# Optimization experiments

Hardware: AMD Instinct MI355X
Metric: run time of the kernel (lower is better)

The kernel has to match this reference:

```python
"""One inference step of a hybrid decoder layer stack (DEPTH layers) serving two request groups with shared weights.

Per layer (pre-RMSNorm, plain residual adds):
  1. parallel head-group mixer: one combined input projection whose columns are partitioned into
     group A (Conformer convolution module, C_CONV channels) and group B (gated DeltaNet, DN_HEADS heads);
     both read the same normalised input; outputs are concatenated and sent through ONE output projection.
  2. memory cross-attention (MEM_HEADS heads) into N_MEM memory tokens.
  3. dense SwiGLU FFN.
Final RMSNorm.

Inputs:
  x_prompt (BATCH, SEQ, D_MODEL), x_sample (DEC_BATCH, DEC_SEQ, D_MODEL), mem_prompt (BATCH, N_MEM, D_MODEL)
  cache_conv        (DEPTH, DEC_BATCH, CONV_WIDTH-1, C_CONV)          last GLU rows for the width-31 depthwise conv
  state_short_conv  (DEPTH, DEC_BATCH, SHORT_CONV-1, QKV_COLS)        last pre-conv q/k/v rows of gated DeltaNet
  state_delta       (DEPTH, DEC_BATCH, DN_HEADS, DN_DK, DN_DV)        gated DeltaNet recurrent matrix
  cache_mem_k/v     (DEPTH, DEC_BATCH, N_MEM, MEM_HEADS, MEM_HD)      projected memory keys / values
  followed by the weights.
Output tuple:
  (y_prompt (BATCH, SEQ, D_MODEL), y_sample (DEC_BATCH, DEC_SEQ, D_MODEL),
   new_conv_p (DEPTH, BATCH, CONV_WIDTH-1, C_CONV), new_short_conv_p (DEPTH, BATCH, SHORT_CONV-1, QKV_COLS),
   new_delta_p (DEPTH, BATCH, DN_HEADS, DN_DK, DN_DV), mem_k_p (DEPTH, BATCH, N_MEM, MEM_HEADS, MEM_HD),
   mem_v_p (DEPTH, BATCH, N_MEM, MEM_HEADS, MEM_HD),
   new_conv_s (DEPTH, DEC_BATCH, CONV_WIDTH-1, C_CONV), new_short_conv_s (DEPTH, DEC_BATCH, SHORT_CONV-1, QKV_COLS),
   new_delta_s (DEPTH, DEC_BATCH, DN_HEADS, DN_DK, DN_DV))
"""
import math
import jax, jax.numpy as jnp
from jax import lax

D_MODEL = 1024
BATCH = 8
SEQ = 2048
DEPTH = 1
DEC_BATCH = 128
DEC_SEQ = 1

D_MIX = D_MODEL
C_CONV = D_MIX // 2
CONV_WIDTH = 31
DN_HEADS = 4
DN_DK = (D_MIX - C_CONV) // DN_HEADS
DN_DV = DN_DK
DN_QK = DN_HEADS * DN_DK
DN_V = DN_HEADS * DN_DV
QKV_COLS = 2 * DN_QK + DN_V
SHORT_CONV = 4
DN_CHUNK = 64
N_MEM = 256
MEM_HEADS = 4
MEM_HD = D_MODEL // MEM_HEADS
D_FF = -(-8 * D_MODEL // (3 * 256)) * 256

O_GLU_A = 0
O_GLU_B = C_CONV
O_QKV = 2 * C_CONV
O_Z = O_QKV + QKV_COLS
O_BETA = O_Z + DN_V
O_DECAY = O_BETA + DN_HEADS
IN_COLS = O_DECAY + DN_HEADS


def rms_norm(x, g, eps=1e-6):
    xf = x.astype(jnp.float32)
    y = xf * lax.rsqrt(jnp.mean(xf * xf, axis=-1, keepdims=True) + eps)
    return (y * g.astype(jnp.float32)).astype(x.dtype)


def layer_norm(x, g, b, eps=1e-5):
    xf = x.astype(jnp.float32)
    mu = jnp.mean(xf, axis=-1, keepdims=True)
    xc = xf - mu
    y = xc * lax.rsqrt(jnp.mean(xc * xc, axis=-1, keepdims=True) + eps)
    return (y * g.astype(jnp.float32) + b.astype(jnp.float32)).astype(x.dtype)


def l2_norm(x, eps=1e-6):
    return x * lax.rsqrt(jnp.sum(x * x, axis=-1, keepdims=True) + eps)


def causal_depthwise_conv(x, buf, w):
    '''x (B, L, C), buf (B, W-1, C) previous inputs, w (W, C) -> y (B, L, C), new buf (B, W-1, C).'''
    xp = jnp.concatenate([buf.astype(x.dtype), x], axis=1)
    y = lax.conv_general_dilated(xp, w[:, None, :].astype(x.dtype), window_strides=(1,), padding='VALID',
                                 dimension_numbers=('NWC', 'WIO', 'NWC'), feature_group_count=x.shape[-1])
    return y, xp[:, xp.shape[1] - (w.shape[0] - 1):]


def gated_delta_chunked(q, k, v, g, beta, s0):
    '''q, k (B, L, H, DK); v (B, L, H, DV); g log-decay, beta (B, L, H); s0 (B, H, DK, DV), all float32.
    Exact chunked form of the per-token recurrence
      S_t = exp(g_t) S_{t-1} (I - beta_t k_t k_t^T) + beta_t k_t v_t^T,  o_t = q_t^T S_t.'''
    bsz, seq = q.shape[0], q.shape[1]
    c = min(DN_CHUNK, seq)
    n = -(-seq // c)
    pad = n * c - seq
    if pad:
        padw = lambda t: jnp.pad(t, [(0, 0), (0, pad)] + [(0, 0)] * (t.ndim - 2))
        q, k, v, g, beta = padw(q), padw(k), padw(v), padw(g), padw(beta)

    def chunks(t):
        t = t.reshape((bsz, n, c) + t.shape[2:])
        return jnp.swapaxes(jnp.swapaxes(t, 0, 1), 2, 3)

    q, k, v, g, beta = chunks(q), chunks(k), chunks(v), chunks(g), chunks(beta)
    gc = jnp.cumsum(g, axis=-1)
    incl = jnp.tril(jnp.ones((c, c), dtype=bool))
    strict = jnp.tril(jnp.ones((c, c), dtype=bool), k=-1)
    decay = jnp.exp(jnp.where(incl, gc[..., :, None] - gc[..., None, :], -jnp.inf))
    kb = k * beta[..., None]
    lower = jnp.where(strict, jnp.einsum('nbhid,nbhjd->nbhij', kb, k) * decay, 0.0)
    a_mat = lower + jnp.eye(c, dtype=lower.dtype)
    u = lax.linalg.triangular_solve(a_mat, v * beta[..., None], left_side=True, lower=True, unit_diagonal=True)
    w = lax.linalg.triangular_solve(a_mat, kb * jnp.exp(gc)[..., None], left_side=True, lower=True,
                                    unit_diagonal=True)
    qk = jnp.where(incl, jnp.einsum('nbhid,nbhjd->nbhij', q, k) * decay, 0.0)

    def step(s, xs):
        q_i, k_i, u_i, w_i, g_i, qk_i = xs
        v_new = u_i - jnp.einsum('bhcd,bhde->bhce', w_i, s)
        o_i = (jnp.einsum('bhcd,bhde->bhce', q_i * jnp.exp(g_i)[..., None], s)
               + jnp.einsum('bhij,bhje->bhie', qk_i, v_new))
        g_last = g_i[..., -1]
        k_dec = k_i * jnp.exp(g_last[..., None] - g_i)[..., None]
        s = s * jnp.exp(g_last)[..., None, None] + jnp.einsum('bhcd,bhce->bhde', k_dec, v_new)
        return s, o_i

    s_fin, o = lax.scan(step, s0, (q, k, u, w, gc, qk))
    o = jnp.swapaxes(jnp.swapaxes(o, 2, 3), 0, 1).reshape(bsz, n * c, o.shape[2], o.shape[-1])[:, :seq]
    return o, s_fin


def parallel_mixer(h, conv_buf, sc_buf, s0, w_in, conv_w, conv_b, conv_ln_g, conv_ln_b, sc_w, a_log, dt_bias,
                   dn_norm, w_out):
    bsz, seq, _ = h.shape
    p = h @ w_in
    u = p[..., O_GLU_A:O_GLU_B] * jax.nn.sigmoid(p[..., O_GLU_B:O_QKV])
    c, new_conv_buf = causal_depthwise_conv(u, conv_buf, conv_w)
    c = jax.nn.silu(layer_norm(c + conv_b, conv_ln_g, conv_ln_b))
    qkv, new_sc_buf = causal_depthwise_conv(p[..., O_QKV:O_Z], sc_buf, sc_w)
    qkv = jax.nn.silu(qkv).astype(jnp.float32)
    q = l2_norm(qkv[..., :DN_QK].reshape(bsz, seq, DN_HEADS, DN_DK)) * (DN_DK ** -0.5)
    k = l2_norm(qkv[..., DN_QK:2 * DN_QK].reshape(bsz, seq, DN_HEADS, DN_DK))
    v = qkv[..., 2 * DN_QK:].reshape(bsz, seq, DN_HEADS, DN_DV)
    beta = jax.nn.sigmoid(p[..., O_BETA:O_DECAY].astype(jnp.float32))
    g = -jnp.exp(a_log.astype(jnp.float32)) * jax.nn.softplus(
        p[..., O_DECAY:IN_COLS].astype(jnp.float32) + dt_bias.astype(jnp.float32))
    o, s_new = gated_delta_chunked(q, k, v, g, beta, s0.astype(jnp.float32))
    z = p[..., O_Z:O_BETA].reshape(bsz, seq, DN_HEADS, DN_DV).astype(jnp.float32)
    o = rms_norm(o, dn_norm) * jax.nn.silu(z)
    d = o.reshape(bsz, seq, DN_V).astype(h.dtype)
    y = jnp.concatenate([c, d], axis=-1) @ w_out
    return y, new_conv_buf, new_sc_buf, s_new.astype(h.dtype)


def memory_kv(mem, norm_mem_kv, w_mk, w_mv):
    bsz, n_mem, _ = mem.shape
    m = rms_norm(mem, norm_mem_kv)
    k = (m @ w_mk).reshape(bsz, n_mem, MEM_HEADS, MEM_HD)
    v = (m @ w_mv).reshape(bsz, n_mem, MEM_HEADS, MEM_HD)
    return k, v


def memory_attend(h, mem_k, mem_v, w_mq, w_mo):
    bsz, seq, _ = h.shape
    q = (h @ w_mq).reshape(bsz, seq, MEM_HEADS, MEM_HD)
    s = jnp.einsum('blhd,bmhd->bhlm', q.astype(jnp.float32), mem_k.astype(jnp.float32)) * (MEM_HD ** -0.5)
    pr = jax.nn.softmax(s, axis=-1)
    o = jnp.einsum('bhlm,bmhd->blhd', pr, mem_v.astype(jnp.float32)).astype(h.dtype)
    return o.reshape(bsz, seq, MEM_HEADS * MEM_HD) @ w_mo


def swiglu(h, w_gate, w_up, w_down):
    return (jax.nn.silu(h @ w_gate) * (h @ w_up)) @ w_down


def decoder_layer(x, conv_buf, sc_buf, s0, mem_k, mem_v, norm_mix, w_in, conv_w, conv_b, conv_ln_g, conv_ln_b,
                  sc_w, a_log, dt_bias, dn_norm, w_out, norm_mem_q, w_mq, w_mo, norm_ffn, w_gate, w_up, w_down):
    y, conv_buf, sc_buf, s = parallel_mixer(rms_norm(x, norm_mix), conv_buf, sc_buf, s0, w_in, conv_w, conv_b,
                                            conv_ln_g, conv_ln_b, sc_w, a_log, dt_bias, dn_norm, w_out)
    x = x + y
    x = x + memory_attend(rms_norm(x, norm_mem_q), mem_k, mem_v, w_mq, w_mo)
    x = x + swiglu(rms_norm(x, norm_ffn), w_gate, w_up, w_down)
    return x, conv_buf, sc_buf, s


def setup_inputs(seed: int = 0) -> dict:
    key = jax.random.key(seed)
    ks = jax.random.split(key, 32)

    def nrm(k, shape, scale):
        return jax.random.normal(k, shape, jnp.float32) * scale

    def gain(k, shape):
        return 1.0 + 0.05 * jax.random.normal(k, shape, jnp.float32)

    dt = jnp.exp(jax.random.uniform(ks[10], (DEPTH, DN_HEADS), jnp.float32, math.log(1e-3), math.log(1e-1)))
    return {
        'x_prompt': nrm(ks[0], (BATCH, SEQ, D_MODEL), 1.0),
        'x_sample': nrm(ks[1], (DEC_BATCH, DEC_SEQ, D_MODEL), 1.0),
        'mem_prompt': nrm(ks[2], (BATCH, N_MEM, D_MODEL), 1.0),
        'cache_conv': nrm(ks[3], (DEPTH, DEC_BATCH, CONV_WIDTH - 1, C_CONV), 0.5),
        'state_short_conv': nrm(ks[4], (DEPTH, DEC_BATCH, SHORT_CONV - 1, QKV_COLS), 1.0),
        'state_delta': nrm(ks[5], (DEPTH, DEC_BATCH, DN_HEADS, DN_DK, DN_DV), 0.1),
        'cache_mem_k': nrm(ks[6], (DEPTH, DEC_BATCH, N_MEM, MEM_HEADS, MEM_HD), 1.0),
        'cache_mem_v': nrm(ks[7], (DEPTH, DEC_BATCH, N_MEM, MEM_HEADS, MEM_HD), 1.0),
        'norm_mix': gain(ks[8], (DEPTH, D_MODEL)),
        'w_in': nrm(ks[9], (DEPTH, D_MODEL, IN_COLS), D_MODEL ** -0.5),
        'conv_w': nrm(ks[11], (DEPTH, CONV_WIDTH, C_CONV), CONV_WIDTH ** -0.5),
        'conv_b': nrm(ks[12], (DEPTH, C_CONV), 0.02),
        'conv_ln_g': gain(ks[13], (DEPTH, C_CONV)),
        'conv_ln_b': nrm(ks[14], (DEPTH, C_CONV), 0.02),
        'sc_w': nrm(ks[15], (DEPTH, SHORT_CONV, QKV_COLS), SHORT_CONV ** -0.5),
        'a_log': jnp.log(jax.random.uniform(ks[16], (DEPTH, DN_HEADS), jnp.float32, 1.0, 16.0)),
        'dt_bias': dt + jnp.log(-jnp.expm1(-dt)),
        'dn_norm': gain(ks[17], (DEPTH, DN_DV)),
        'w_out': nrm(ks[18], (DEPTH, D_MIX, D_MODEL), D_MIX ** -0.5),
        'norm_mem_q': gain(ks[19], (DEPTH, D_MODEL)),
        'norm_mem_kv': gain(ks[20], (DEPTH, D_MODEL)),
        'w_mq': nrm(ks[21], (DEPTH, D_MODEL, MEM_HEADS * MEM_HD), D_MODEL ** -0.5),
        'w_mk': nrm(ks[22], (DEPTH, D_MODEL, MEM_HEADS * MEM_HD), D_MODEL ** -0.5),
        'w_mv': nrm(ks[23], (DEPTH, D_MODEL, MEM_HEADS * MEM_HD), D_MODEL ** -0.5),
        'w_mo': nrm(ks[24], (DEPTH, MEM_HEADS * MEM_HD, D_MODEL), (MEM_HEADS * MEM_HD) ** -0.5),
        'norm_ffn': gain(ks[25], (DEPTH, D_MODEL)),
        'w_gate': nrm(ks[26], (DEPTH, D_MODEL, D_FF), D_MODEL ** -0.5),
        'w_up': nrm(ks[27], (DEPTH, D_MODEL, D_FF), D_MODEL ** -0.5),
        'w_down': nrm(ks[28], (DEPTH, D_FF, D_MODEL), D_FF ** -0.5),
        'norm_f': gain(ks[29], (D_MODEL,)),
    }


def reference(x_prompt, x_sample, mem_prompt, cache_conv, state_short_conv, state_delta, cache_mem_k, cache_mem_v,
              norm_mix, w_in, conv_w, conv_b, conv_ln_g, conv_ln_b, sc_w, a_log, dt_bias, dn_norm, w_out,
              norm_mem_q, norm_mem_kv, w_mq, w_mk, w_mv, w_mo, norm_ffn, w_gate, w_up, w_down, norm_f):
    bp = x_prompt.shape[0]
    dt_ = x_prompt.dtype
    xp, xs = x_prompt, x_sample
    conv_p, sc_p, dl_p, mk_p, mv_p = [], [], [], [], []
    conv_s, sc_s, dl_s = [], [], []
    for l in range(DEPTH):
        lw = (norm_mix[l], w_in[l], conv_w[l], conv_b[l], conv_ln_g[l], conv_ln_b[l], sc_w[l], a_log[l],
              dt_bias[l], dn_norm[l], w_out[l], norm_mem_q[l], w_mq[l], w_mo[l], norm_ffn[l], w_gate[l],
              w_up[l], w_down[l])
        mk, mv = memory_kv(mem_prompt, norm_mem_kv[l], w_mk[l], w_mv[l])
        xp, cb, sb, st = decoder_layer(
            xp, jnp.zeros((bp, CONV_WIDTH - 1, C_CONV), dt_), jnp.zeros((bp, SHORT_CONV - 1, QKV_COLS), dt_),
            jnp.zeros((bp, DN_HEADS, DN_DK, DN_DV), dt_), mk, mv, *lw)
        conv_p.append(cb); sc_p.append(sb); dl_p.append(st); mk_p.append(mk); mv_p.append(mv)
        xs, cb, sb, st = decoder_layer(xs, cache_conv[l], state_short_conv[l], state_delta[l], cache_mem_k[l],
                                       cache_mem_v[l], *lw)
        conv_s.append(cb); sc_s.append(sb); dl_s.append(st)
    y_prompt = rms_norm(xp, norm_f)
    y_sample = rms_norm(xs, norm_f)
    return (y_prompt, y_sample, jnp.stack(conv_p), jnp.stack(sc_p), jnp.stack(dl_p), jnp.stack(mk_p),
            jnp.stack(mv_p), jnp.stack(conv_s), jnp.stack(sc_s), jnp.stack(dl_s))
```

## Files before the change

### kernel.hip

```cpp
#include <hip/hip_runtime.h>
#include <cstdio>
#include <cstdint>
#define MK_PER_PHASE 0
namespace pg8 {
#define PG8_LAS __attribute__((address_space(3)))
typedef unsigned short bf16_t;
typedef short bf16x8 __attribute__((ext_vector_type(8)));
typedef float f32x4 __attribute__((ext_vector_type(4)));
typedef unsigned u32x4 __attribute__((ext_vector_type(4)));
constexpr int BM = 256, BK = 64, HALF = 128, HTB = HALF * BK * 2  , STAGE_BYTES = 8 * HTB, NXCD = 8, WGM = 8;

__host__ __device__ __forceinline__ int lds_byte(int r, int c) { const int st = (r >> 4) * 2 + (c >> 5), rr = r & 15, cc = c & 31, ob = rr * 64 + cc * 2; return st * 1024 + (ob ^ (((ob >> 9) & 1) << 5)); }
__host__ __device__ __forceinline__ void stage_rc(int b, int& R, int& C) { const int st = b / 1024, sb = b % 1024, swz = sb ^ (((sb >> 9) & 1) << 5); R = (st >> 1) * 16 + swz / 64; C = (st & 1) * 32 + (swz % 64) / 2; }
__host__ __device__ __forceinline__ int perm32(int rho) { const int n = rho >> 4, i = rho & 15; return 8 * (i >> 2) + 4 * n + (i & 3); }

struct Unit { int pm, pn; };
struct Gemm { const bf16_t* A; const bf16_t* Bt; int M, N, K; };

struct StaticOrder {
    int nM, nN, nwg, G, c;
    __host__ __device__ __forceinline__ void init(int M, int N, int G_, int c_) { nM = M / BM; nN = N / BM; nwg = nM * nN; G = G_; c = c_; }
    __host__ __device__ __forceinline__ bool next(int i, Unit& u) const {
        const long L = (long)i * G + c; if (L >= nwg) return false;
        int wgid = (int)L; { const int q = nwg / NXCD, r = nwg % NXCD, xcd = wgid % NXCD, off = wgid / NXCD; wgid = (xcd < r ? xcd * (q + 1) : r * (q + 1) + (xcd - r) * q) + off; }
        const int nig = WGM * nN, gid = wgid / nig, fm = gid * WGM, gsz = (nM - fm) < WGM ? (nM - fm) : WGM;
        u.pm = fm + ((wgid % nig) % gsz); u.pn = (wgid % nig) / gsz; return true;
    }
    __device__ __forceinline__ void a_ready(const Unit&) const {}
    __device__ __forceinline__ void done(const Unit&) const {}
};

__device__ __forceinline__ unsigned cvt_pk_bf16(float lo, float hi) { unsigned r; asm volatile("v_cvt_pk_bf16_f32 %0, %1, %2" : "=v"(r) : "v"(lo), "v"(hi)); return r; }
typedef float f32x2_t __attribute__((ext_vector_type(2))); typedef __bf16 bf16x2_t __attribute__((ext_vector_type(2)));
__device__ __forceinline__ unsigned pk2(float lo, float hi) { f32x2_t v = {lo, hi}; bf16x2_t b = __builtin_convertvector(v, bf16x2_t); return __builtin_bit_cast(unsigned, b); }
__device__ __forceinline__ float sigm(float x) { return __builtin_amdgcn_rcpf(1.f + __expf(-x)); }
__device__ __forceinline__ float silu(float x) { return x * __builtin_amdgcn_rcpf(1.f + __expf(-x)); }
__device__ __forceinline__ u32x4 pk8(const f32x4& a, const f32x4& b) { u32x4 w; w.x = pk2(a[0], a[1]); w.y = pk2(a[2], a[3]); w.z = pk2(b[0], b[1]); w.w = pk2(b[2], b[3]); return w; }
constexpr int PBLD = 2560;
constexpr int MPROMPT = 16384;
constexpr float RMS_EPS = 1e-6f;

struct EpiIn {
    static constexpr bool PERM = true, AFTER_DRAIN = false;
    bf16_t* PB;
    __device__ __forceinline__ void operator()(const f32x4 (&acc)[2][2][4][2], const Unit& u, int wr, int wc, int fr, int fq) const {
        const int row0 = u.pm * BM + wr * 64 + fr;
        if (u.pn < 4) {
            const int ch0 = u.pn * 128 + wc * 32 + 8 * fq;
#pragma unroll
            for (int ai = 0; ai < 2; ++ai)
#pragma unroll
                for (int m = 0; m < 4; ++m) {
                    bf16_t* rowp = PB + (size_t)(row0 + ai * HALF + m * 16) * PBLD + ch0;
                    f32x4 v0, v1;
#pragma unroll
                    for (int i = 0; i < 4; ++i) { v0[i] = acc[ai][0][m][0][i] * sigm(acc[ai][1][m][0][i]); v1[i] = acc[ai][0][m][1][i] * sigm(acc[ai][1][m][1][i]); }
                    *(u32x4*)rowp = pk8(v0, v1);
                }
        } else {
            const int col0 = u.pn * BM - 512 + wc * 32 + 8 * fq;
#pragma unroll
            for (int ai = 0; ai < 2; ++ai)
#pragma unroll
                for (int m = 0; m < 4; ++m) {
                    bf16_t* rowp = PB + (size_t)(row0 + ai * HALF + m * 16) * PBLD + col0;
#pragma unroll
                    for (int bj = 0; bj < 2; ++bj) *(u32x4*)(rowp + bj * HALF) = pk8(acc[ai][bj][m][0], acc[ai][bj][m][1]);
                }
        }
    }
};

struct EpiKV {
    static constexpr bool PERM = true, AFTER_DRAIN = false;
    float* outK; float* outV; bf16_t* KB; bf16_t* VT;
    __device__ __forceinline__ void operator()(const f32x4 (&acc)[2][2][4][2], const Unit& u, int wr, int wc, int fr, int fq) const {
        const int row0 = u.pm * BM + wr * 64 + fr;
        const bool isv = u.pn >= 4;
        const int c0 = (isv ? u.pn - 4 : u.pn) * BM + wc * 32 + 8 * fq;
        float* outp = isv ? outV : outK;
#pragma unroll
        for (int ai = 0; ai < 2; ++ai)
#pragma unroll
            for (int m = 0; m < 4; ++m) {
                const int row = row0 + ai * HALF + m * 16;
#pragma unroll
                for (int bj = 0; bj < 2; ++bj) {
                    const int col = c0 + bj * HALF;
                    const f32x4 a = acc[ai][bj][m][0], b = acc[ai][bj][m][1];
                    *(f32x4*)(outp + (size_t)row * 1024 + col) = a; *(f32x4*)(outp + (size_t)row * 1024 + col + 4) = b;
                    const u32x4 w = pk8(a, b);
                    if (!isv) *(u32x4*)(KB + (size_t)row * 1024 + col) = w;
                    else {
                        bf16_t* vp = VT + (size_t)col * 2048 + row;
                        vp[0 * 2048] = (bf16_t)(w.x & 0xffffu); vp[1 * 2048] = (bf16_t)(w.x >> 16); vp[2 * 2048] = (bf16_t)(w.y & 0xffffu); vp[3 * 2048] = (bf16_t)(w.y >> 16);
                        vp[4 * 2048] = (bf16_t)(w.z & 0xffffu); vp[5 * 2048] = (bf16_t)(w.z >> 16); vp[6 * 2048] = (bf16_t)(w.w & 0xffffu); vp[7 * 2048] = (bf16_t)(w.w >> 16);
                    }
                }
            }
    }
};

__device__ __forceinline__ f32x4 bf4lo(unsigned a, unsigned b) { return (f32x4){__uint_as_float(a << 16), __uint_as_float(a & 0xffff0000u), __uint_as_float(b << 16), __uint_as_float(b & 0xffff0000u)}; }
template <bool BASE_F32> struct EpiRes {
    static constexpr bool PERM = true, AFTER_DRAIN = false;
    const float* basef; const bf16_t* baseb; bf16_t* outb; float* ss;
    __device__ __forceinline__ void operator()(const f32x4 (&acc)[2][2][4][2], const Unit& u, int wr, int wc, int fr, int fq) const {
        const int row0 = u.pm * BM + wr * 64 + fr; const int col0 = u.pn * BM + wc * 32 + 8 * fq;
#pragma unroll
        for (int ai = 0; ai < 2; ++ai) {
            f32x4 pre[4][2][2];
#pragma unroll
            for (int m = 0; m < 4; ++m)
#pragma unroll
                for (int bj = 0; bj < 2; ++bj) { const size_t off = (size_t)(row0 + ai * HALF + m * 16) * 1024 + col0 + bj * HALF;
                    if (BASE_F32) { pre[m][bj][0] = *(const f32x4*)(basef + off); pre[m][bj][1] = *(const f32x4*)(basef + off + 4); }
                    else { const u32x4 w = *(const u32x4*)(baseb + off); pre[m][bj][0] = bf4lo(w.x, w.y); pre[m][bj][1] = bf4lo(w.z, w.w); } }
            __builtin_amdgcn_sched_barrier(0);
#pragma unroll
            for (int m = 0; m < 4; ++m) {
                const int row = row0 + ai * HALF + m * 16; const size_t off = (size_t)row * 1024 + col0;
                float s = 0.f;
#pragma unroll
                for (int bj = 0; bj < 2; ++bj) {
                    const f32x4 v0 = acc[ai][bj][m][0] + pre[m][bj][0], v1 = acc[ai][bj][m][1] + pre[m][bj][1];
                    s += (v0[0] * v0[0] + v0[1] * v0[1]) + (v0[2] * v0[2] + v0[3] * v0[3]) + (v1[0] * v1[0] + v1[1] * v1[1]) + (v1[2] * v1[2] + v1[3] * v1[3]);
                    *(u32x4*)(outb + off + bj * HALF) = pk8(v0, v1);
                }
                s += __shfl_xor(s, 16); s += __shfl_xor(s, 32);
                if (fq == 0) atomicAdd(ss + row, s);
            }
        }
    }
};

struct EpiQ {
    static constexpr bool PERM = true, AFTER_DRAIN = false;
    bf16_t* Q; const float* ss; float c2;
    __device__ __forceinline__ void operator()(const f32x4 (&acc)[2][2][4][2], const Unit& u, int wr, int wc, int fr, int fq) const {
        const int row0 = u.pm * BM + wr * 64 + fr; const int col0 = u.pn * BM + wc * 32 + 8 * fq;
#pragma unroll
        for (int ai = 0; ai < 2; ++ai)
#pragma unroll
            for (int m = 0; m < 4; ++m) {
                const int row = row0 + ai * HALF + m * 16;
                const float rs = __builtin_amdgcn_rsqf(ss[row] * (1.f / 1024.f) + RMS_EPS) * c2;
#pragma unroll
                for (int bj = 0; bj < 2; ++bj) *(u32x4*)(Q + (size_t)row * 1024 + col0 + bj * HALF) = pk8(acc[ai][bj][m][0] * rs, acc[ai][bj][m][1] * rs);
            }
    }
};

struct EpiGU {
    static constexpr bool PERM = true, AFTER_DRAIN = false;
    bf16_t* T; const float* ss;
    __device__ __forceinline__ void operator()(const f32x4 (&acc)[2][2][4][2], const Unit& u, int wr, int wc, int fr, int fq) const {
        const int row0 = u.pm * BM + wr * 64 + fr; const int ch0 = u.pn * 128 + wc * 32 + 8 * fq;
#pragma unroll
        for (int ai = 0; ai < 2; ++ai)
#pragma unroll
            for (int m = 0; m < 4; ++m) {
                const int row = row0 + ai * HALF + m * 16;
                const float rs = __builtin_amdgcn_rsqf(ss[row] * (1.f / 1024.f) + RMS_EPS);
                f32x4 v0, v1;
#pragma unroll
                for (int i = 0; i < 4; ++i) { v0[i] = silu(acc[ai][0][m][0][i] * rs) * (acc[ai][1][m][0][i] * rs); v1[i] = silu(acc[ai][0][m][1][i] * rs) * (acc[ai][1][m][1][i] * rs); }
                *(u32x4*)(T + (size_t)row * 2816 + ch0) = pk8(v0, v1);
            }
    }
};


struct EpiResNorm {
    static constexpr bool PERM = true, AFTER_DRAIN = true;
    const bf16_t* base; float* out; const float* gain; float* xbuf; unsigned* cnt; unsigned* tmo;
    __device__ __forceinline__ void fused(f32x4 (&acc)[2][2][4][2], const Unit& u, int wr, int wc, int fr, int fq, PG8_LAS unsigned char* lds, int wid, int lane) const {
        PG8_LAS float* P = (PG8_LAS float*)lds;
        PG8_LAS float* S = (PG8_LAS float*)(lds + 4096);
        PG8_LAS unsigned* flag = (PG8_LAS unsigned*)(lds + 4096 + 1024);
        const int row0 = u.pm * BM + wr * 64 + fr; const int col0 = u.pn * BM + wc * 32 + 8 * fq;
#pragma unroll
        for (int ai = 0; ai < 2; ++ai) {
            f32x4 pre[4][2][2];
#pragma unroll
            for (int m = 0; m < 4; ++m)
#pragma unroll
                for (int bj = 0; bj < 2; ++bj) { const size_t off = (size_t)(row0 + ai * HALF + m * 16) * 1024 + col0 + bj * HALF; const u32x4 w = *(const u32x4*)(base + off); pre[m][bj][0] = bf4lo(w.x, w.y); pre[m][bj][1] = bf4lo(w.z, w.w); }
            __builtin_amdgcn_sched_barrier(0);
#pragma unroll
            for (int m = 0; m < 4; ++m) {
                float s = 0.f;
#pragma unroll
                for (int bj = 0; bj < 2; ++bj) {
                    const f32x4 v0 = acc[ai][bj][m][0] + pre[m][bj][0], v1 = acc[ai][bj][m][1] + pre[m][bj][1];
                    acc[ai][bj][m][0] = v0; acc[ai][bj][m][1] = v1;
                    s += (v0[0] * v0[0] + v0[1] * v0[1]) + (v0[2] * v0[2] + v0[3] * v0[3]) + (v1[0] * v1[0] + v1[1] * v1[1]) + (v1[2] * v1[2] + v1[3] * v1[3]);
                }
                s += __shfl_xor(s, 16); s += __shfl_xor(s, 32);
                if (fq == 0) P[(ai * HALF + wr * 64 + m * 16 + fr) * 4 + wc] = s;
            }
        }
        asm volatile("s_waitcnt lgkmcnt(0)" ::: "memory"); __builtin_amdgcn_s_barrier(); asm volatile("" ::: "memory");
        const int row = wid * 64 + lane;
        if (wid < 4) {
            const float t = (P[row * 4 + 0] + P[row * 4 + 1]) + (P[row * 4 + 2] + P[row * 4 + 3]);
            __hip_atomic_store(xbuf + (size_t)(u.pm * BM + row) * 4 + u.pn, t, __ATOMIC_RELAXED, __HIP_MEMORY_SCOPE_AGENT);
            asm volatile("s_waitcnt vmcnt(0)" ::: "memory");
            if (lane == 0) __hip_atomic_fetch_add(cnt + 64 * u.pm, 1u, __ATOMIC_RELAXED, __HIP_MEMORY_SCOPE_AGENT);
        }
        if (wid == 0) {
            unsigned spins = 0; bool dead = false;
            while ((unsigned)__builtin_amdgcn_readfirstlane(__hip_atomic_load(cnt + 64 * u.pm, __ATOMIC_RELAXED, __HIP_MEMORY_SCOPE_AGENT)) < 16u) {
                __builtin_amdgcn_s_sleep(2);
                if (++spins > (1u << 22)) { dead = true; if (lane == 0) __hip_atomic_store(tmo, 1u, __ATOMIC_RELAXED, __HIP_MEMORY_SCOPE_AGENT); break; }
            }
            __builtin_amdgcn_fence(__ATOMIC_ACQUIRE, "agent");
            if (lane == 0) flag[0] = dead ? 1u : 0u;
        }
        asm volatile("s_waitcnt vmcnt(0) lgkmcnt(0)" ::: "memory"); __builtin_amdgcn_s_barrier(); asm volatile("" ::: "memory");
        if (wid < 4) {
            const float* sl = xbuf + (size_t)(u.pm * BM + row) * 4; float t = 0.f;
#pragma unroll
            for (int q = 0; q < 4; ++q) t += __hip_atomic_load(sl + q, __ATOMIC_RELAXED, __HIP_MEMORY_SCOPE_AGENT);
            S[row] = __builtin_amdgcn_rsqf(t * (1.f / 1024.f) + RMS_EPS);
        }
        asm volatile("s_waitcnt vmcnt(0) lgkmcnt(0)" ::: "memory"); __builtin_amdgcn_s_barrier(); asm volatile("" ::: "memory");
        f32x4 gv[2][2];
#pragma unroll
        for (int bj = 0; bj < 2; ++bj) { gv[bj][0] = *(const f32x4*)(gain + col0 + bj * HALF); gv[bj][1] = *(const f32x4*)(gain + col0 + bj * HALF + 4); }
#pragma unroll
        for (int ai = 0; ai < 2; ++ai)
#pragma unroll
            for (int m = 0; m < 4; ++m) {
                const int rl = ai * HALF + wr * 64 + m * 16 + fr; const float rs = S[rl]; const size_t off = (size_t)(u.pm * BM + rl) * 1024 + col0;
#pragma unroll
                for (int bj = 0; bj < 2; ++bj) { *(f32x4*)(out + off + bj * HALF) = acc[ai][bj][m][0] * rs * gv[bj][0]; *(f32x4*)(out + off + bj * HALF + 4) = acc[ai][bj][m][1] * rs * gv[bj][1]; }
            }
    }
};

template <class Epi, class Sched, bool ALIGN_EPI = false, bool SP2 = false>
__device__ __forceinline__ void gemm_phase(PG8_LAS unsigned char* lds, const Gemm g, const Sched& S, const Epi& E) {
    const int tid = threadIdx.x, wid = __builtin_amdgcn_readfirstlane(tid >> 6), lane = tid & 63, wr = wid >> 2, wc = wid & 3, fr = lane & 15, fq = lane >> 4;
    const int K = g.K, nt = K / BK;
    unsigned voffA[2], voffB[2];
#pragma unroll
    for (int i = 0; i < 2; ++i) { int R, C; stage_rc(tid * 16 + i * 8192, R, C); const int Rb = Epi::PERM ? ((R & ~31) + perm32(R & 31)) : R;
        voffA[i] = (unsigned)(R * K + C) * 2u; voffB[i] = (unsigned)(Rb * K + C) * 2u; }
    const size_t kstep = (size_t)(BK * 2);
    const size_t hstep = (size_t)HALF * K * 2;
    const size_t tstep = 2 * hstep;
    const unsigned ldsw = (unsigned)wid * 1024u;
    const int aoff = lds_byte(wr * 64 + fr, fq * 8), boff = lds_byte(wc * 32 + fr, fq * 8);
#define PG8_SA(b, h) (((b) * 2 + (h)) * HTB)
#define PG8_SB(b, h) ((4 + (b) * 2 + (h)) * HTB)
#define PG8_STAGE(bufoff, gbase, voff) do { _Pragma("unroll") for (int _i = 0; _i < 2; ++_i) \
        __builtin_amdgcn_global_load_lds((const unsigned*)((const char*)(gbase) + (voff)[_i]), (PG8_LAS unsigned*)(lds + (bufoff) + ldsw + _i * 8192), 16, 0, 0); } while (0)
#define PG8_LDA(dst, b, h) do { _Pragma("unroll") for (int m = 0; m < 4; ++m) _Pragma("unroll") for (int k = 0; k < 2; ++k) dst[m][k] = *(const PG8_LAS bf16x8*)(lds + PG8_SA(b, h) + aoff + m * 2048 + k * 1024); } while (0)
#define PG8_LDB(dst, b, h) do { _Pragma("unroll") for (int n = 0; n < 2; ++n) _Pragma("unroll") for (int k = 0; k < 2; ++k) dst[n][k] = *(const PG8_LAS bf16x8*)(lds + PG8_SB(b, h) + boff + n * 2048 + k * 1024); } while (0)
#define PG8_MMA(ai, bj, At, Bt) do { __builtin_amdgcn_s_setprio(1); _Pragma("unroll") for (int m = 0; m < 4; ++m) _Pragma("unroll") for (int n = 0; n < 2; ++n) _Pragma("unroll") for (int k = 0; k < 2; ++k) \
        acc[ai][bj][m][n] = __builtin_amdgcn_mfma_f32_16x16x32_bf16(Bt[n][k], At[m][k], acc[ai][bj][m][n], 0, 0, 0); __builtin_amdgcn_s_setprio(0); } while (0)
#define PG8_WAIT_V(n) asm volatile("s_waitcnt vmcnt(" #n ")" ::: "memory")
#define PG8_WAIT_L(n) asm volatile("s_waitcnt lgkmcnt(" #n ")" ::: "memory")
#define PG8_BAR __builtin_amdgcn_s_barrier()
#define PG8_SCHED __builtin_amdgcn_sched_barrier(0)
    Unit cur, nxt; int ui = 0;
    if (!S.next(0, cur)) return;
    f32x4 acc[2][2][4][2];
#pragma unroll
    for (int a = 0; a < 2; ++a)
#pragma unroll
        for (int b = 0; b < 2; ++b)
#pragma unroll
            for (int m = 0; m < 4; ++m)
#pragma unroll
                for (int n = 0; n < 2; ++n) acc[a][b][m][n] = (f32x4){0.f, 0.f, 0.f, 0.f};
    bf16x8 At[4][2], B0[2][2], B1[2][2];
    const char* cA = (const char*)g.A + (size_t)cur.pm * tstep; const char* cB = (const char*)g.Bt + (size_t)cur.pn * tstep;
    S.a_ready(cur);
    if constexpr (SP2) {
        PG8_STAGE(PG8_SB(0, 0), cB, voffB); PG8_STAGE(PG8_SB(0, 1), cB + hstep, voffB); PG8_STAGE(PG8_SA(0, 0), cA, voffA); PG8_STAGE(PG8_SA(0, 1), cA + hstep, voffA);
        if (wr == 1) PG8_BAR;
        PG8_WAIT_V(2); PG8_BAR;
        PG8_STAGE(PG8_SB(1, 0), cB + kstep, voffB); PG8_STAGE(PG8_SA(1, 0), cA + kstep, voffA); PG8_STAGE(PG8_SB(1, 1), cB + hstep + kstep, voffB);
        PG8_WAIT_V(6); PG8_BAR;
    } else {
        PG8_STAGE(PG8_SB(0, 0), cB, voffB); PG8_STAGE(PG8_SA(0, 0), cA, voffA); PG8_STAGE(PG8_SB(0, 1), cB + hstep, voffB); PG8_STAGE(PG8_SA(0, 1), cA + hstep, voffA);
        if (wr == 1) PG8_BAR;
        PG8_WAIT_V(4); PG8_BAR;
        PG8_STAGE(PG8_SB(1, 0), cB + kstep, voffB); PG8_STAGE(PG8_SA(1, 0), cA + kstep, voffA); PG8_STAGE(PG8_SB(1, 1), cB + hstep + kstep, voffB);
        PG8_WAIT_V(6); PG8_BAR;
    }
    for (;;) {
        const bool has_next = S.next(ui + 1, nxt);
        const char* nA = has_next ? (const char*)g.A + (size_t)nxt.pm * tstep : cA; const char* nB = has_next ? (const char*)g.Bt + (size_t)nxt.pn * tstep : cB;
        for (int t = 0; t < nt; t += 2) {
            const bool last = (t == nt - 2);
            const char* a1 = cA + (size_t)(t + 1) * kstep;
            const char* a2 = last ? nA : cA + (size_t)(t + 2) * kstep; const char* b2 = last ? nB : cB + (size_t)(t + 2) * kstep;
            const char* a3 = a2 + kstep; const char* b3 = b2 + kstep;
            if (last && has_next) S.a_ready(nxt);
            if constexpr (SP2) {
            PG8_LDB(B0, 0, 0); PG8_LDB(B1, 0, 1); PG8_SCHED; PG8_LDA(At, 0, 0); PG8_STAGE(PG8_SA(1, 1), a1 + hstep, voffA);
            PG8_WAIT_V(8); PG8_WAIT_L(0); PG8_BAR; PG8_MMA(0, 0, At, B0); PG8_MMA(0, 1, At, B1); PG8_BAR; PG8_SCHED;
            PG8_LDA(At, 0, 1); PG8_STAGE(PG8_SB(0, 0), b2, voffB); PG8_STAGE(PG8_SB(0, 1), b2 + hstep, voffB); PG8_STAGE(PG8_SA(0, 0), a2, voffA);
            PG8_WAIT_V(8); PG8_WAIT_L(0); PG8_BAR; PG8_MMA(1, 0, At, B0); PG8_MMA(1, 1, At, B1); PG8_BAR; PG8_SCHED;
            PG8_LDB(B0, 1, 0); PG8_LDB(B1, 1, 1); PG8_SCHED; PG8_LDA(At, 1, 0); PG8_STAGE(PG8_SA(0, 1), a2 + hstep, voffA);
            PG8_WAIT_V(8); PG8_WAIT_L(0); PG8_BAR; PG8_MMA(0, 0, At, B0); PG8_MMA(0, 1, At, B1); PG8_BAR; PG8_SCHED;
            PG8_LDA(At, 1, 1); PG8_STAGE(PG8_SB(1, 0), b3, voffB); PG8_STAGE(PG8_SB(1, 1), b3 + hstep, voffB); PG8_STAGE(PG8_SA(1, 0), a3, voffA);
            PG8_WAIT_V(8); PG8_WAIT_L(0); PG8_BAR; PG8_MMA(1, 0, At, B0); PG8_MMA(1, 1, At, B1); PG8_BAR; PG8_SCHED;
            } else {
            PG8_LDB(B0, 0, 0); PG8_SCHED; PG8_LDA(At, 0, 0); PG8_STAGE(PG8_SA(1, 1), a1 + hstep, voffA);
            PG8_WAIT_L(8); PG8_BAR; PG8_WAIT_L(0); PG8_MMA(0, 0, At, B0); PG8_BAR; PG8_SCHED;
            PG8_LDB(B1, 0, 1); PG8_STAGE(PG8_SB(0, 0), b2, voffB);
            PG8_BAR; PG8_WAIT_L(0); PG8_MMA(0, 1, At, B1); PG8_BAR;
            PG8_LDA(At, 0, 1); PG8_STAGE(PG8_SA(0, 0), a2, voffA);
            PG8_BAR; PG8_WAIT_L(0); PG8_MMA(1, 0, At, B0); PG8_BAR; PG8_SCHED;
            PG8_STAGE(PG8_SB(0, 1), b2 + hstep, voffB);
            PG8_WAIT_V(6); PG8_BAR; PG8_MMA(1, 1, At, B1); PG8_BAR;
            PG8_LDB(B0, 1, 0); PG8_SCHED; PG8_LDA(At, 1, 0); PG8_STAGE(PG8_SA(0, 1), a2 + hstep, voffA);
            PG8_WAIT_L(8); PG8_BAR; PG8_WAIT_L(0); PG8_MMA(0, 0, At, B0); PG8_BAR; PG8_SCHED;
            PG8_LDB(B1, 1, 1); PG8_STAGE(PG8_SB(1, 0), b3, voffB);
            PG8_BAR; PG8_WAIT_L(0); PG8_MMA(0, 1, At, B1); PG8_BAR;
            PG8_LDA(At, 1, 1); PG8_STAGE(PG8_SA(1, 0), a3, voffA);
            PG8_BAR; PG8_WAIT_L(0); PG8_MMA(1, 0, At, B0); PG8_BAR; PG8_SCHED;
            PG8_STAGE(PG8_SB(1, 1), b3 + hstep, voffB);
            PG8_WAIT_V(6); PG8_BAR; PG8_MMA(1, 1, At, B1); PG8_BAR;
            }
        }
        if constexpr (ALIGN_EPI) { if (wr == 0) PG8_BAR; }
        if constexpr (!Epi::AFTER_DRAIN) { E(acc, cur, wr, wc, fr, fq); S.done(cur); }
        if (!has_next) break;
#pragma unroll
        for (int a = 0; a < 2; ++a)
#pragma unroll
            for (int b = 0; b < 2; ++b)
#pragma unroll
                for (int m = 0; m < 4; ++m)
#pragma unroll
                    for (int n = 0; n < 2; ++n) acc[a][b][m][n] = (f32x4){0.f, 0.f, 0.f, 0.f};
        cur = nxt; cA = nA; cB = nB; ++ui;
        if constexpr (ALIGN_EPI) { if (wr == 1) PG8_BAR; }
    }
    PG8_WAIT_V(0);
    if constexpr (!ALIGN_EPI) { if (wr == 0) PG8_BAR; }
    PG8_BAR;
    if constexpr (Epi::AFTER_DRAIN) { E.fused(acc, cur, wr, wc, fr, fq, lds, wid, lane); S.done(cur); }
#undef PG8_SA
#undef PG8_SB
#undef PG8_STAGE
#undef PG8_LDA
#undef PG8_LDB
#undef PG8_MMA
#undef PG8_WAIT_V
#undef PG8_WAIT_L
#undef PG8_BAR
#undef PG8_SCHED
}
}

constexpr int NWAVES = 8;
#ifndef MK_PER_PHASE
#define MK_PER_PHASE 0
#endif
constexpr int N_PHASES = 10;

constexpr int DM = 1024, NB = 8, SEQ = 2048, MP = NB * SEQ  , DEC = 128, MV = MP + DEC  , MR = 16640  ;
constexpr int CC = 512, CW = 31, NH = 4, DKV = 128, QKVN = 1536, NMEM = 256, MHD = 256, DFF = 2816, INC = 3080;
constexpr int PBLD = pg8::PBLD;
constexpr int NCHUNK = NB * NH * 32;
constexpr float RMS_EPS = 1e-6f;
constexpr float ATT_C2 = 0.0625f * 1.4426950408889634f;

constexpr size_t OUT_YP = 0, OUT_YS = 16777216, OUT_CONVP = 16908288, OUT_SCP = 17031168, OUT_DLP = 17068032, OUT_MKP = 17592320, OUT_MVP = 19689472,
                 OUT_CONVS = 21786624, OUT_SCS = 23752704, OUT_DLS = 24342528, OUT_END = 32731136;

constexpr size_t MiB = 1u << 20;
constexpr size_t WS_CTL = 0, CTL_ZERO_BYTES = 1 * MiB;
constexpr size_t WS_WIN = 1 * MiB, WS_WOUT = 7 * MiB, WS_WMQ = 9 * MiB, WS_WMKV = 11 * MiB, WS_WMO = 15 * MiB, WS_WGU = 17 * MiB, WS_WDN = 28 * MiB;
constexpr size_t WS_BG = 34 * MiB, WS_MEMN = 35 * MiB, WS_KB = 39 * MiB, WS_VT = 43 * MiB, WS_GL = 47 * MiB, WS_X1S = 47 * MiB + 65536, WS_XBUF = 47 * MiB + 655360;
constexpr size_t WS_RA = 48 * MiB;
constexpr size_t WS_RB = 138 * MiB;
constexpr size_t WS_RC = 171 * MiB;
constexpr size_t WS_RD = 220 * MiB;
constexpr size_t WS_U = WS_RD, WS_W = 252 * MiB, WS_QG = 268 * MiB, WS_KDT = 284 * MiB, WS_QK = 300 * MiB;
constexpr size_t WS_RE = 308 * MiB;
constexpr size_t WS_RF = 341 * MiB;
constexpr size_t WS_END = 406 * MiB;
constexpr int CW_TMO = 0, CW_CODE = 1, CW_BAR = 4096, CW_SS1 = 65536, CW_SS2 = 98304, CW_SS3 = 131072, CW_PANEL = 200000;

constexpr int RING_OFF = 0, RING_BYTES = 143360;
constexpr int LDSCTL_OFF = RING_BYTES, MISC_OFF = LDSCTL_OFF + 320;
constexpr int LDS_BYTES = 147456;

#define GAS __attribute__((address_space(1)))
#define LAS __attribute__((address_space(3)))
typedef unsigned short bf16;
typedef unsigned v4u __attribute__((ext_vector_type(4)));
typedef unsigned v2u __attribute__((ext_vector_type(2)));
typedef float f32x4 __attribute__((ext_vector_type(4)));
typedef float f32x16 __attribute__((ext_vector_type(16)));
typedef short bf16x8 __attribute__((ext_vector_type(8)));
typedef GAS unsigned gu32;
#define RLX_AGENT __ATOMIC_RELAXED, __HIP_MEMORY_SCOPE_AGENT
#define LDS_WAIT() asm volatile("s_waitcnt lgkmcnt(0)" ::: "memory")
#define VM_WAIT() asm volatile("s_waitcnt vmcnt(0)" ::: "memory")
using pg8::pk2; using pg8::silu; using pg8::sigm;
__device__ __forceinline__ float bf2f(unsigned b) { return __uint_as_float(b << 16); }
__device__ __forceinline__ float bflo(unsigned w) { return __uint_as_float(w << 16); }
__device__ __forceinline__ float bfhi(unsigned w) { return __uint_as_float(w & 0xffff0000u); }
__device__ __forceinline__ void unpack8(const v4u& w, float (&f)[8]) { f[0] = bflo(w.x); f[1] = bfhi(w.x); f[2] = bflo(w.y); f[3] = bfhi(w.y); f[4] = bflo(w.z); f[5] = bfhi(w.z); f[6] = bflo(w.w); f[7] = bfhi(w.w); }
__device__ __forceinline__ v4u pack8(const float (&f)[8]) { v4u w; w.x = pk2(f[0], f[1]); w.y = pk2(f[2], f[3]); w.z = pk2(f[4], f[5]); w.w = pk2(f[6], f[7]); return w; }
__device__ __forceinline__ float wave_sum(float v) {
#pragma unroll
    for (int o = 1; o < 64; o <<= 1) v += __shfl_xor(v, o);
    return v;
}
__device__ __forceinline__ float wave_max(float v) {
#pragma unroll
    for (int o = 1; o < 64; o <<= 1) v = fmaxf(v, __shfl_xor(v, o));
    return v;
}

#define XB_TMO      128
#define XB_XCNT(j)  (256  + 64 * (j))
#define XB_XSUB(j)  (1280 + 64 * (j))
#define XB_XGEN(j)  (2304 + 64 * (j))
#define XB_TOP      3328
#define XB_TOPGEN   3392
#define XCD_BAR_WORDS 3456
#define XB_SPIN_CAP (1u << 18)

__device__ __forceinline__ unsigned xb_ld(unsigned* p)              { return __hip_atomic_load(p, __ATOMIC_RELAXED, __HIP_MEMORY_SCOPE_AGENT); }
__device__ __forceinline__ unsigned xb_add(unsigned* p, unsigned v) { return __hip_atomic_fetch_add(p, v, __ATOMIC_RELAXED, __HIP_MEMORY_SCOPE_AGENT); }
__device__ __forceinline__ unsigned xb_xcc_id() { return (unsigned)__builtin_amdgcn_s_getreg((3 << 11) | 20) & 0xFu; }
#define XB_SPIN(cond, bar) do { unsigned _sp = 0; while (cond) { __builtin_amdgcn_s_sleep(1); \
    if ((++_sp & 255u) == 0u) { if (xb_ld(&(bar)[XB_TMO])) break; if (_sp > XB_SPIN_CAP) { atomicAdd(&(bar)[XB_TMO], 1u); break; } } } } while (0)

struct XcdBarrier {
    unsigned* bar; unsigned x;
    volatile LAS unsigned* st;
};

__device__ __forceinline__ XcdBarrier xcd_barrier_post(unsigned* bar, volatile LAS unsigned* st) {
    XcdBarrier b; b.bar = bar; b.x = xb_xcc_id(); b.st = st;
    if (threadIdx.x == 0) (void)xb_add(&bar[XB_XCNT(b.x)], 1u);
    return b;
}
__device__ __forceinline__ void xcd_barrier_complete(unsigned* bar, unsigned x, unsigned& nloc, unsigned& nx) {
    const unsigned G = gridDim.x * gridDim.y * gridDim.z;
    unsigned sum, cnt, mine, sp = 0u;
    for (;;) {
        sum = 0u; cnt = 0u; mine = 0u;
#pragma unroll
        for (unsigned j = 0; j < 16; ++j) { const unsigned c = xb_ld(&bar[XB_XCNT(j)]); sum += c; cnt += (c > 0u) ? 1u : 0u; mine = (j == x) ? c : mine; }
        if (sum == G) break;
        __builtin_amdgcn_s_sleep(1);
        if ((++sp & 255u) == 0u) { if (xb_ld(&bar[XB_TMO])) break; if (sp > XB_SPIN_CAP) { atomicAdd(&bar[XB_TMO], 1u); break; } }
    }
    nloc = mine > 0u ? mine : 1u; nx = cnt > 0u ? cnt : 1u;
}

__device__ __forceinline__ void xcd_barrier(const XcdBarrier& b) {
    asm volatile("s_waitcnt vmcnt(0)" ::: "memory");
    __syncthreads();
    if (threadIdx.x == 0) {
        unsigned* bar = b.bar;
        __builtin_amdgcn_s_waitcnt(0);
        unsigned nloc = b.st[0], nx = b.st[1];
        if (nloc == 0u) { xcd_barrier_complete(bar, b.x, nloc, nx); b.st[0] = nloc; b.st[1] = nx; }
        const unsigned old = xb_add(&bar[XB_XSUB(b.x)], 1u);
        const unsigned gen = old / nloc;
        if (old + 1u == (gen + 1u) * nloc) {
            __builtin_amdgcn_fence(__ATOMIC_RELEASE, "agent");
            asm volatile("s_waitcnt vmcnt(0)" ::: "memory");
            const unsigned og = xb_add(&bar[XB_TOP], 1u);
            const unsigned tg = og / nx;
            if (og + 1u == (tg + 1u) * nx) xb_add(&bar[XB_TOPGEN], 1u);
            else XB_SPIN(xb_ld(&bar[XB_TOPGEN]) == tg, bar);
            __builtin_amdgcn_fence(__ATOMIC_ACQUIRE, "agent");
            xb_add(&bar[XB_XGEN(b.x)], 1u);
            asm volatile("s_waitcnt vmcnt(0)" ::: "memory");
        } else {
            XB_SPIN(xb_ld(&bar[XB_XGEN(b.x)]) == gen, bar);
            __builtin_amdgcn_fence(__ATOMIC_ACQUIRE, "agent");
            asm volatile("s_waitcnt vmcnt(0)" ::: "memory");
        }
    }
    __syncthreads();
}

struct Args { const float* in[30]; float* out; unsigned char* ws; int ph_lo, ph_hi, li, pad; };
struct Frame {
    LAS unsigned char* lds;
    volatile LAS unsigned* MISC;
    gu32* ctl;
    int tid, lane, wave;
    int vcu, G;
};
enum { I_XP = 0, I_XS, I_MEM, I_CCONV, I_SSC, I_SDELTA, I_CMK, I_CMV, I_NMIX, I_WIN, I_CONVW, I_CONVB, I_LNG, I_LNB, I_SCW, I_ALOG, I_DTB, I_DNN, I_WOUT,
       I_NMQ, I_NMKV, I_WMQ, I_WMK, I_WMV, I_WMO, I_NFFN, I_WG, I_WU, I_WD, I_NF };

struct TrJob { const float* W; const float* gain; bf16* WT; int ldw, k0, c0, K, r0; };
__device__ __forceinline__ void tr_load(const TrJob& j, int lane, f32x4 (&v)[8]) {
    const float* p = j.W + (size_t)(j.k0 + (lane >> 3)) * j.ldw + j.c0 + (lane & 7) * 4;
#pragma unroll
    for (int i = 0; i < 8; ++i) v[i] = *(const GAS f32x4*)(p + (size_t)(8 * i) * j.ldw);
}
__device__ __forceinline__ void tr_finish(const TrJob& j, const f32x4 (&v)[8], LAS float* scr, int lane) {
#pragma unroll
    for (int i = 0; i < 8; ++i) { LAS float* d = scr + (8 * i + (lane >> 3)) * 33 + (lane & 7) * 4; d[0] = v[i][0]; d[1] = v[i][1]; d[2] = v[i][2]; d[3] = v[i][3]; }
    LDS_WAIT(); asm volatile("" ::: "memory");
    const int c = lane & 7;
    float gv[8];
#pragma unroll
    for (int i = 0; i < 8; ++i) gv[i] = j.gain ? j.gain[j.k0 + 8 * c + i] : 1.f;
#pragma unroll
    for (int q = 0; q < 4; ++q) { const int n = (lane >> 3) + 8 * q; const LAS float* s = scr + (8 * c) * 33 + n;
        v4u o; o.x = pk2(s[0 * 33] * gv[0], s[1 * 33] * gv[1]); o.y = pk2(s[2 * 33] * gv[2], s[3 * 33] * gv[3]); o.z = pk2(s[4 * 33] * gv[4], s[5 * 33] * gv[5]); o.w = pk2(s[6 * 33] * gv[6], s[7 * 33] * gv[7]);
        *(GAS v4u*)(j.WT + (size_t)(j.r0 + n) * j.K + j.k0 + 8 * c) = o; }
    LDS_WAIT(); asm volatile("" ::: "memory");
}
__device__ __forceinline__ float softplusf_(float x) { return x > 20.f ? x : log1pf(__expf(x)); }

__device__ __forceinline__ void p0_prologue(const Args& A, Frame& F) {
    LAS float* scr = (LAS float*)(F.lds + RING_OFF + F.wave * 8448);
    const int gw = F.vcu * NWAVES + F.wave, NGW = F.G * NWAVES;
    unsigned char* ws = A.ws;
    const float* const pWMK = A.in[I_WMK]; const float* const pWMV = A.in[I_WMV]; const float* const pWG = A.in[I_WG]; const float* const pWU = A.in[I_WU];
    const float* const pXP = A.in[I_XP]; const float* const pXS = A.in[I_XS];
    constexpr int I_A = 96 * 16, I_B = 32 * 16, I_D = 64 * 16, I_F = 176 * 16, I_G = 32 * 44;
    constexpr int NITEMS = I_A + I_B + I_B + I_D + I_B + I_F + I_G;
    const float* const pWIN = A.in[I_WIN]; const float* const pWOUT = A.in[I_WOUT]; const float* const pWMQ = A.in[I_WMQ]; const float* const pWMO = A.in[I_WMO]; const float* const pWD = A.in[I_WD];
    const float* const pNMQ = A.in[I_NMQ]; const float* const pNFFN = A.in[I_NFFN];
#define TR_DECODE(J, IT) do { int r = (IT); \
        if (r < I_A) { const int nb = r % 96, kb = r / 96, j0 = 32 * nb; int src = j0; \
            if (j0 < 1024) { const int tile = j0 >> 8, local = j0 & 255; src = local < 128 ? 128 * tile + local : 512 + 128 * tile + (local - 128); } \
            J = TrJob{pWIN, nullptr, (bf16*)(ws + WS_WIN), INC, 64 * kb, src, DM, j0}; break; } r -= I_A; \
        if (r < I_B) { const int nb = r % 32, kb = r / 32; J = TrJob{pWOUT, nullptr, (bf16*)(ws + WS_WOUT), DM, 64 * kb, 32 * nb, DM, 32 * nb}; break; } r -= I_B; \
        if (r < I_B) { const int nb = r % 32, kb = r / 32; J = TrJob{pWMQ, pNMQ, (bf16*)(ws + WS_WMQ), DM, 64 * kb, 32 * nb, DM, 32 * nb}; break; } r -= I_B; \
        if (r < I_D) { const int nb = r % 64, kb = r / 64, j0 = 32 * nb; const bool isv = j0 >= 1024; \
            J = TrJob{isv ? pWMV : pWMK, nullptr, (bf16*)(ws + WS_WMKV), DM, 64 * kb, isv ? j0 - 1024 : j0, DM, j0}; break; } r -= I_D; \
        if (r < I_B) { const int nb = r % 32, kb = r / 32; J = TrJob{pWMO, nullptr, (bf16*)(ws + WS_WMO), DM, 64 * kb, 32 * nb, DM, 32 * nb}; break; } r -= I_B; \
        if (r < I_F) { const int nb = r % 176, kb = r / 176, j0 = 32 * nb, tile = j0 >> 8, local = j0 & 255; const bool up = local >= 128; \
            J = TrJob{up ? pWU : pWG, pNFFN, (bf16*)(ws + WS_WGU), DFF, 64 * kb, 128 * tile + (up ? local - 128 : local), DM, j0}; break; } r -= I_F; \
        { const int nb = r % 32, kb = r / 32; J = TrJob{pWD, nullptr, (bf16*)(ws + WS_WDN), DM, 64 * kb, 32 * nb, DFF, 32 * nb}; } } while (0)
    {
        TrJob jc, jn; f32x4 vc[8], vn[8];
        int it = gw;
        if (it < NITEMS) { TR_DECODE(jc, it); tr_load(jc, F.lane, vc); }
#pragma unroll 1
        for (; it < NITEMS; it += NGW) {
            const int itn = it + NGW;
            if (itn < NITEMS) { TR_DECODE(jn, itn); tr_load(jn, F.lane, vn); }
            tr_finish(jc, vc, scr, F.lane);
            jc = jn;
#pragma unroll
            for (int i = 0; i < 8; ++i) vc[i] = vn[i];
        }
    }
#undef TR_DECODE
    {
        bf16* H = (bf16*)(ws + WS_RB); float* BG = (float*)(ws + WS_BG);
        const float* win = A.in[I_WIN]; const float* gain = A.in[I_NMIX];
        float w8[4][4][8];
#pragma unroll
        for (int j = 0; j < 4; ++j)
#pragma unroll
            for (int i = 0; i < 4; ++i) { const int k = 256 * j + 4 * F.lane + i; const f32x4 a = *(const f32x4*)(win + (size_t)k * INC + 3072), b = *(const f32x4*)(win + (size_t)k * INC + 3076);
                w8[j][i][0] = a[0]; w8[j][i][1] = a[1]; w8[j][i][2] = a[2]; w8[j][i][3] = a[3]; w8[j][i][4] = b[0]; w8[j][i][5] = b[1]; w8[j][i][6] = b[2]; w8[j][i][7] = b[3]; }
        f32x4 gn[4];
#pragma unroll
        for (int j = 0; j < 4; ++j) gn[j] = *(const f32x4*)(gain + 256 * j + 4 * F.lane);
        const f32x4 alog4 = *(const f32x4*)A.in[I_ALOG], dtb4 = *(const f32x4*)A.in[I_DTB];
        const bool hi5 = (F.lane & 32) != 0, b4 = (F.lane & 16) != 0, b3 = (F.lane & 8) != 0; const int cidx = (hi5 ? 4 : 0) + (b4 ? 2 : 0) + (b3 ? 1 : 0), c3 = cidx & 3;
        const float myea = expf(c3 == 0 ? alog4[0] : c3 == 1 ? alog4[1] : c3 == 2 ? alog4[2] : alog4[3]);
        const float mydtb = (cidx < 4) ? 0.f : (c3 == 0 ? dtb4[0] : c3 == 1 ? dtb4[1] : c3 == 2 ? dtb4[2] : dtb4[3]);
        f32x4 v[4], nv[4];
        { const int m0 = gw; if (m0 < MV) { const GAS f32x4* xr = (const GAS f32x4*)((m0 < MP) ? pXP + (size_t)m0 * DM : pXS + (size_t)(m0 - MP) * DM) + F.lane;
#pragma unroll
            for (int j = 0; j < 4; ++j) v[j] = xr[64 * j]; } }
#pragma unroll 1
        for (int m = gw; m < MR; m += NGW) {
            GAS unsigned long long* o8 = (GAS unsigned long long*)(H + (size_t)m * DM) + F.lane;
            { const int mn = m + NGW; if (mn < MV) { const GAS f32x4* xr = (const GAS f32x4*)((mn < MP) ? pXP + (size_t)mn * DM : pXS + (size_t)(mn - MP) * DM) + F.lane;
#pragma unroll
                for (int j = 0; j < 4; ++j) nv[j] = xr[64 * j]; } }
            if (m >= MV) {
#pragma unroll
                for (int j = 0; j < 4; ++j) o8[64 * j] = 0ull;
                if (F.lane < 8) BG[(size_t)m * 8 + F.lane] = 0.f;
                continue;
            }
            float s2 = 0.f;
#pragma unroll
            for (int j = 0; j < 4; ++j) s2 += (v[j][0] * v[j][0] + v[j][1] * v[j][1]) + (v[j][2] * v[j][2] + v[j][3] * v[j][3]);
            const float rstd = 1.f / sqrtf(wave_sum(s2) * (1.f / DM) + RMS_EPS);
            float p8[8];
#pragma unroll
            for (int c = 0; c < 8; ++c) p8[c] = 0.f;
#pragma unroll
            for (int j = 0; j < 4; ++j) { v[j] = v[j] * rstd * gn[j];
#pragma unroll
                for (int i = 0; i < 4; ++i)
#pragma unroll
                    for (int c = 0; c < 8; ++c) p8[c] += v[j][i] * w8[j][i][c];
                o8[64 * j] = (unsigned long long)pk2(v[j][0], v[j][1]) | ((unsigned long long)pk2(v[j][2], v[j][3]) << 32); }
            float z;
            { float r4[4], q2[2];
#pragma unroll
              for (int i = 0; i < 4; ++i) { const float send = hi5 ? p8[i] : p8[4 + i], keep = hi5 ? p8[4 + i] : p8[i]; r4[i] = keep + __shfl_xor(send, 32); }
#pragma unroll
              for (int i = 0; i < 2; ++i) { const float send = b4 ? r4[i] : r4[2 + i], keep = b4 ? r4[2 + i] : r4[i]; q2[i] = keep + __shfl_xor(send, 16); }
              { const float send = b3 ? q2[0] : q2[1], keep = b3 ? q2[1] : q2[0]; z = keep + __shfl_xor(send, 8); }
              z += __shfl_xor(z, 4); z += __shfl_xor(z, 2); z += __shfl_xor(z, 1); }
            { const float xs = z + mydtb;
              const float sp = xs > 20.f ? xs : (xs < -15.f ? __expf(xs) : __logf(1.f + __expf(xs)));
              const float val = (cidx < 4) ? __builtin_amdgcn_rcpf(1.f + __expf(-z)) : -myea * sp;
              if ((F.lane & 7) == 0) BG[(size_t)m * 8 + cidx] = val; }
#pragma unroll
            for (int j = 0; j < 4; ++j) v[j] = nv[j];
        }
    }
    {
        bf16* MN = (bf16*)(ws + WS_MEMN); const float* gain = A.in[I_NMKV];
        f32x4 gn[4];
#pragma unroll
        for (int j = 0; j < 4; ++j) gn[j] = *(const f32x4*)(gain + 256 * j + 4 * F.lane);
        for (int m = gw; m < NB * NMEM; m += NGW) {
            const GAS f32x4* xr = (const GAS f32x4*)(A.in[I_MEM] + (size_t)m * DM) + F.lane;
            f32x4 v[4]; float s2 = 0.f;
#pragma unroll
            for (int j = 0; j < 4; ++j) { v[j] = xr[64 * j]; s2 += (v[j][0] * v[j][0] + v[j][1] * v[j][1]) + (v[j][2] * v[j][2] + v[j][3] * v[j][3]); }
            const float rstd = 1.f / sqrtf(wave_sum(s2) * (1.f / DM) + RMS_EPS);
            GAS unsigned long long* o8 = (GAS unsigned long long*)(MN + (size_t)m * DM) + F.lane;
#pragma unroll
            for (int j = 0; j < 4; ++j) { v[j] = v[j] * rstd * gn[j]; o8[64 * j] = (unsigned long long)pk2(v[j][0], v[j][1]) | ((unsigned long long)pk2(v[j][2], v[j][3]) << 32); }
        }
    }
}

__device__ __forceinline__ void conv_tile(const Args& A, Frame& F, int b, int tile) {
    const bf16* PB = (const bf16*)(A.ws + WS_RA); bf16* CD = (bf16*)(A.ws + WS_RB); bf16* QC = (bf16*)(A.ws + WS_RC);
    int oz; asm volatile("v_mov_b32 %0, 0" : "=v"(oz));
    const int c = F.tid + oz; const int row0 = b * SEQ + tile * 64;
    LAS float* Y = (LAS float*)(F.lds + RING_OFF);
    {
        float w[CW];
#pragma unroll
        for (int j = 0; j < CW; ++j) w[j] = A.in[I_CONVW][j * CC + c];
        const float bias = A.in[I_CONVB][c];
        float uv[46];
        const unsigned rb = (unsigned)(b * SEQ + tile * 64);
#pragma unroll
        for (int i = 0; i < 30; ++i) { const int tk = tile * 64 - 30 + i; const unsigned tkc = tk < 0 ? 0u : (unsigned)tk; const float vv = bf2f(PB[(unsigned)(b * SEQ + tkc) * (unsigned)PBLD + (unsigned)c]); uv[i] = (tk >= 0) ? vv : 0.f; }
#pragma unroll 1
        for (int seg = 0; seg < 4; ++seg) {
#pragma unroll
            for (int i = 0; i < 16; ++i) uv[30 + i] = bf2f(PB[(rb + (unsigned)(seg * 16 + i)) * (unsigned)PBLD + (unsigned)c]);
#pragma unroll
            for (int t = 0; t < 16; ++t) { float a = bias;
#pragma unroll
                for (int j = 0; j < CW; ++j) a += w[j] * uv[t + j];
                Y[(seg * 16 + t) * CC + c] = a; }
#pragma unroll
            for (int i = 0; i < 30; ++i) uv[i] = uv[i + 16];
        }
    }
    __syncthreads();
    {
        const int ch0 = 8 * F.lane + oz;
        const f32x4 g0 = *(const f32x4*)(A.in[I_LNG] + ch0), g1 = *(const f32x4*)(A.in[I_LNG] + ch0 + 4), b0 = *(const f32x4*)(A.in[I_LNB] + ch0), b1 = *(const f32x4*)(A.in[I_LNB] + ch0 + 4);
#pragma unroll 2
        for (int tt = 0; tt < 8; ++tt) { const int t = 8 * F.wave + tt;
            f32x4 y0 = *(const LAS f32x4*)(Y + t * CC + ch0), y1 = *(const LAS f32x4*)(Y + t * CC + ch0 + 4);
            const float mean = wave_sum((y0[0] + y0[1]) + (y0[2] + y0[3]) + (y1[0] + y1[1]) + (y1[2] + y1[3])) * (1.f / CC);
            y0 = y0 - mean; y1 = y1 - mean;
            const float var = wave_sum((y0[0] * y0[0] + y0[1] * y0[1]) + (y0[2] * y0[2] + y0[3] * y0[3]) + (y1[0] * y1[0] + y1[1] * y1[1]) + (y1[2] * y1[2] + y1[3] * y1[3])) * (1.f / CC);
            const float rstd = 1.f / sqrtf(var + 1e-5f);
            y0 = y0 * rstd * g0 + b0; y1 = y1 * rstd * g1 + b1;
            float o[8];
#pragma unroll
            for (int i = 0; i < 4; ++i) { o[i] = silu(y0[i]); o[4 + i] = silu(y1[i]); }
            *(GAS v4u*)(CD + (size_t)(row0 + t) * DM + ch0) = pack8(o); }
    }
    if (tile == 31) {
        float* oc = A.out + OUT_CONVP + (size_t)b * 30 * CC;
        float tv[30];
#pragma unroll
        for (int j = 0; j < 30; ++j) tv[j] = bf2f(PB[(size_t)(b * SEQ + SEQ - 30 + j) * PBLD + c]);
        __builtin_amdgcn_sched_barrier(0);
#pragma unroll
        for (int j = 0; j < 30; ++j) oc[j * CC + c] = tv[j];
        float* os = A.out + OUT_SCP + (size_t)b * 3 * QKVN;
        float sv[9];
#pragma unroll
        for (int q = 0; q < 9; ++q) { const int e = F.tid + q * (NWAVES * 64); const int j = e / QKVN, ch = e % QKVN; sv[q] = bf2f(PB[(size_t)(b * SEQ + SEQ - 3 + j) * PBLD + 512 + ch]); }
        __builtin_amdgcn_sched_barrier(0);
#pragma unroll
        for (int q = 0; q < 9; ++q) os[F.tid + q * (NWAVES * 64)] = sv[q];
    }
    {
        const int t0 = tile * 64 + 8 * F.wave;
#pragma unroll 1
        for (int p = 0; p < 3; ++p) {
            const int ch0 = 512 * p + 8 * F.lane + oz;
            float wsc[4][8];
#pragma unroll
            for (int j = 0; j < 4; ++j) { const f32x4 a = *(const f32x4*)(A.in[I_SCW] + j * QKVN + ch0), bb = *(const f32x4*)(A.in[I_SCW] + j * QKVN + ch0 + 4);
#pragma unroll
                for (int i = 0; i < 4; ++i) { wsc[j][i] = a[i]; wsc[j][4 + i] = bb[i]; } }
            float win[3][8];
#pragma unroll
            for (int j = 0; j < 3; ++j) { const int tk = t0 - 3 + j; const int tkc = tk < 0 ? 0 : tk;
                const v4u x = *(const GAS v4u*)(PB + (size_t)(b * SEQ + tkc) * PBLD + 512 + ch0); unpack8(x, win[j]);
#pragma unroll
                for (int i = 0; i < 8; ++i) win[j][i] = (tk >= 0) ? win[j][i] : 0.f; }
#pragma unroll
            for (int tt = 0; tt < 8; ++tt) {
                float cur[8]; { const v4u x = *(const GAS v4u*)(PB + (size_t)(b * SEQ + t0 + tt) * PBLD + 512 + ch0); unpack8(x, cur); }
                float y[8]; float ss = 0.f;
#pragma unroll
                for (int i = 0; i < 8; ++i) { const float a = wsc[0][i] * win[0][i] + wsc[1][i] * win[1][i] + wsc[2][i] * win[2][i] + wsc[3][i] * cur[i]; y[i] = silu(a); ss += y[i] * y[i]; }
                if (p < 2) { ss += __shfl_xor(ss, 1); ss += __shfl_xor(ss, 2); ss += __shfl_xor(ss, 4); ss += __shfl_xor(ss, 8);
                    const float sc = (1.f / sqrtf(ss + 1e-6f)) * (p == 0 ? 0.08838834764831845f : 1.f);
#pragma unroll
                    for (int i = 0; i < 8; ++i) y[i] *= sc; }
                *(GAS v4u*)(QC + (size_t)(b * SEQ + t0 + tt) * QKVN + ch0) = pack8(y);
#pragma unroll
                for (int i = 0; i < 8; ++i) { win[0][i] = win[1][i]; win[1][i] = win[2][i]; win[2][i] = cur[i]; }
            }
        }
    }
    __syncthreads();
}
__device__ __forceinline__ void conv_sample(const Args& A, Frame& F, int s) {
    const bf16* PB = (const bf16*)(A.ws + WS_RA); bf16* CD = (bf16*)(A.ws + WS_RB); bf16* QC = (bf16*)(A.ws + WS_RC);
    const int c = F.tid; const size_t row = (size_t)MP + s;
    LAS float* Y = (LAS float*)(F.lds + RING_OFF);
    {
        const float* cache = A.in[I_CCONV] + (size_t)s * 30 * CC; float* oc = A.out + OUT_CONVS + (size_t)s * 30 * CC;
        const float us = bf2f(PB[row * PBLD + c]);
        float a = A.in[I_CONVB][c];
        float cv[30], wv[31];
#pragma unroll
        for (int j = 0; j < 30; ++j) { cv[j] = cache[j * CC + c]; wv[j] = A.in[I_CONVW][j * CC + c]; }
        wv[30] = A.in[I_CONVW][30 * CC + c];
        __builtin_amdgcn_sched_barrier(0);
#pragma unroll
        for (int j = 0; j < 30; ++j) { a += wv[j] * cv[j]; oc[j * CC + c] = (j < 29) ? cv[j + 1] : us; }
        a += wv[30] * us;
        Y[c] = a;
    }
    __syncthreads();
    if (F.wave == 7) {
        const int ch0 = 8 * F.lane;
        const f32x4 g0 = *(const f32x4*)(A.in[I_LNG] + ch0), g1 = *(const f32x4*)(A.in[I_LNG] + ch0 + 4), b0 = *(const f32x4*)(A.in[I_LNB] + ch0), b1 = *(const f32x4*)(A.in[I_LNB] + ch0 + 4);
        f32x4 y0 = *(const LAS f32x4*)(Y + ch0), y1 = *(const LAS f32x4*)(Y + ch0 + 4);
        const float mean = wave_sum((y0[0] + y0[1]) + (y0[2] + y0[3]) + (y1[0] + y1[1]) + (y1[2] + y1[3])) * (1.f / CC);
        y0 = y0 - mean; y1 = y1 - mean;
        const float var = wave_sum((y0[0] * y0[0] + y0[1] * y0[1]) + (y0[2] * y0[2] + y0[3] * y0[3]) + (y1[0] * y1[0] + y1[1] * y1[1]) + (y1[2] * y1[2] + y1[3] * y1[3])) * (1.f / CC);
        const float rstd = 1.f / sqrtf(var + 1e-5f);
        y0 = y0 * rstd * g0 + b0; y1 = y1 * rstd * g1 + b1;
        float o[8];
#pragma unroll
        for (int i = 0; i < 4; ++i) { o[i] = silu(y0[i]); o[4 + i] = silu(y1[i]); }
        *(GAS v4u*)(CD + row * DM + ch0) = pack8(o);
    }
    if (F.wave < 3) {
        const int p = F.wave; const int ch0 = 512 * p + 8 * F.lane;
        const float* st = A.in[I_SSC] + (size_t)s * 3 * QKVN; float* os = A.out + OUT_SCS + (size_t)s * 3 * QKVN;
        float win[3][8], cur[8], y[8];
#pragma unroll
        for (int j = 0; j < 3; ++j) { const f32x4 a = *(const f32x4*)(st + j * QKVN + ch0), bb = *(const f32x4*)(st + j * QKVN + ch0 + 4);
#pragma unroll
            for (int i = 0; i < 4; ++i) { win[j][i] = a[i]; win[j][4 + i] = bb[i]; } }
        { const v4u x = *(const GAS v4u*)(PB + row * PBLD + 512 + ch0); unpack8(x, cur); }
        float ss = 0.f;
#pragma unroll
        for (int i = 0; i < 8; ++i) { float a = 0.f;
#pragma unroll
            for (int j = 0; j < 3; ++j) a += A.in[I_SCW][j * QKVN + ch0 + i] * win[j][i];
            a += A.in[I_SCW][3 * QKVN + ch0 + i] * cur[i]; y[i] = silu(a); ss += y[i] * y[i]; }
        if (p < 2) { ss += __shfl_xor(ss, 1); ss += __shfl_xor(ss, 2); ss += __shfl_xor(ss, 4); ss += __shfl_xor(ss, 8);
            const float sc = (1.f / sqrtf(ss + 1e-6f)) * (p == 0 ? 0.08838834764831845f : 1.f);
#pragma unroll
            for (int i = 0; i < 8; ++i) y[i] *= sc; }
        *(GAS v4u*)(QC + row * QKVN + ch0) = pack8(y);
#pragma unroll
        for (int j = 0; j < 3; ++j) { f32x4 a, bb;
#pragma unroll
            for (int i = 0; i < 4; ++i) { a[i] = (j < 2) ? win[j + 1][i] : cur[i]; bb[i] = (j < 2) ? win[j + 1][4 + i] : cur[4 + i]; }
            *(f32x4*)(os + j * QKVN + ch0) = a; *(f32x4*)(os + j * QKVN + ch0 + 4) = bb; }
    }
    __syncthreads();
}

__device__ __forceinline__ bf16x8 lds_frag16(const LAS unsigned char* p) { return *(const LAS bf16x8*)p; }
__device__ __forceinline__ void d1_chunk(const Args& A, Frame& F, int ci) {
    using pg8::f32x4;
    const int b = ci >> 7, h = (ci >> 5) & 3, n = ci & 31; const int row0 = b * SEQ + n * 64;
    const bf16* QC = (const bf16*)(A.ws + WS_RC); const float* BG = (const float*)(A.ws + WS_BG);
    float* Ug = (float*)(A.ws + WS_U) + (size_t)ci * 8192; bf16* Wg = (bf16*)(A.ws + WS_W) + (size_t)ci * 8192; bf16* QGg = (bf16*)(A.ws + WS_QG) + (size_t)ci * 8192;
    bf16* KDTg = (bf16*)(A.ws + WS_KDT) + (size_t)ci * 8192; bf16* QKg = (bf16*)(A.ws + WS_QK) + (size_t)ci * 4096; float* GLg = (float*)(A.ws + WS_GL);
    constexpr int OFF_K = 0, OFF_Q = 17408, OFF_VBT = 34816, OFF_KBGT = 53248, OFF_L = 71680, OFF_T = 89088, OFF_GC = 98304, OFF_BETA = 98560, OFF_EG = 98816, OFF_TM = 99072, OFF_X = 116480, LS = 68;
    LAS unsigned char* L = F.lds + RING_OFF;
    LAS float* gcs = (LAS float*)(L + OFF_GC); LAS float* betas = (LAS float*)(L + OFF_BETA); LAS float* egs = (LAS float*)(L + OFF_EG); LAS float* Lm = (LAS float*)(L + OFF_L); LAS float* Tm = (LAS float*)(L + OFF_TM); LAS float* Xm = (LAS float*)(L + OFF_X);
    const int fr = F.lane & 15, fq = F.lane >> 4;
    if (F.wave == 0) {
        float g = BG[(size_t)(row0 + F.lane) * 8 + 4 + h]; const float be = BG[(size_t)(row0 + F.lane) * 8 + h];
#pragma unroll
        for (int o = 1; o < 64; o <<= 1) { const float v = __shfl_up(g, o); if (F.lane >= o) g += v; }
        gcs[F.lane] = g; betas[F.lane] = be; egs[F.lane] = __expf(g);
    }
    __syncthreads();
    {
        const int t = F.tid >> 3, part = F.tid & 7;
        const bf16* rp = QC + (size_t)(row0 + t) * QKVN + h * 128 + part * 16;
        const v4u q0 = *(const GAS v4u*)(rp), q1 = *(const GAS v4u*)(rp + 8), k0 = *(const GAS v4u*)(rp + 512), k1 = *(const GAS v4u*)(rp + 520), v0 = *(const GAS v4u*)(rp + 1024), v1 = *(const GAS v4u*)(rp + 1032);
        *(LAS v4u*)(L + OFF_K + t * 272 + part * 32) = k0; *(LAS v4u*)(L + OFF_K + t * 272 + part * 32 + 16) = k1;
        *(LAS v4u*)(L + OFF_Q + t * 272 + part * 32) = q0; *(LAS v4u*)(L + OFF_Q + t * 272 + part * 32 + 16) = q1;
        const float be = betas[t], beg = be * egs[t];
        float kf[16], vf[16];
        { float tmp[8]; unpack8(k0, tmp);
#pragma unroll
          for (int i = 0; i < 8; ++i) kf[i] = tmp[i]; unpack8(k1, tmp);
#pragma unroll
          for (int i = 0; i < 8; ++i) kf[8 + i] = tmp[i]; unpack8(v0, tmp);
#pragma unroll
          for (int i = 0; i < 8; ++i) vf[i] = tmp[i]; unpack8(v1, tmp);
#pragma unroll
          for (int i = 0; i < 8; ++i) vf[8 + i] = tmp[i]; }
#pragma unroll
        for (int i = 0; i < 16; ++i) { const int d = part * 16 + i;
            *(LAS unsigned short*)(L + OFF_VBT + d * 144 + t * 2) = (unsigned short)(pk2(vf[i] * be, 0.f) & 0xffffu);
            *(LAS unsigned short*)(L + OFF_KBGT + d * 144 + t * 2) = (unsigned short)(pk2(kf[i] * beg, 0.f) & 0xffffu); }
    }
    __syncthreads();
#pragma unroll 1
    for (int x = 0; x < 4; ++x) {
        const int tile = F.wave * 4 + x, which = tile >> 4, ti = (tile >> 2) & 3, tj = tile & 3;
        f32x4 acc = (f32x4){0.f, 0.f, 0.f, 0.f};
        if (ti >= tj) {
            const LAS unsigned char* ap = L + (which ? OFF_Q : OFF_K) + (ti * 16 + fr) * 272 + fq * 16; const LAS unsigned char* bp = L + OFF_K + (tj * 16 + fr) * 272 + fq * 16;
#pragma unroll
            for (int kk = 0; kk < 4; ++kk) acc = __builtin_amdgcn_mfma_f32_16x16x32_bf16(lds_frag16(ap + kk * 64), lds_frag16(bp + kk * 64), acc, 0, 0, 0);
        }
        const int j = tj * 16 + fr; const float gj = gcs[j];
#pragma unroll
        for (int r = 0; r < 4; ++r) { const int i = ti * 16 + 4 * fq + r; const float dec = __expf(gcs[i] - gj);
            if (which == 0) Lm[i * LS + j] = (i > j) ? betas[i] * acc[r] * dec : 0.f;
            else QKg[i * 64 + j] = (bf16)(pk2((i >= j) ? acc[r] * dec : 0.f, 0.f) & 0xffffu); }
    }
    __syncthreads();
    for (int e = F.tid; e < 64 * LS; e += NWAVES * 64) Tm[e] = 0.f;
    __syncthreads();
    if (F.wave == 0) {
        const LAS float* Lb = Lm + (16 * fq) * LS + 16 * fq;
        float t[16];
#pragma unroll
        for (int i = 0; i < 16; ++i) {
            float a0 = 0.f, a1 = 0.f, a2 = 0.f, a3 = 0.f;
#pragma unroll
            for (int j4 = 0; j4 < (i + 3) / 4; ++j4) { const f32x4 lv = *(const LAS f32x4*)(Lb + i * LS + 4 * j4);
                if (4 * j4 + 0 < i) a0 += lv[0] * t[4 * j4 + 0]; if (4 * j4 + 1 < i) a1 += lv[1] * t[4 * j4 + 1]; if (4 * j4 + 2 < i) a2 += lv[2] * t[4 * j4 + 2]; if (4 * j4 + 3 < i) a3 += lv[3] * t[4 * j4 + 3]; }
            t[i] = ((fr == i) ? 1.f : 0.f) - ((a0 + a1) + (a2 + a3));
        }
#pragma unroll
        for (int i = 0; i < 16; ++i) Tm[(16 * fq + i) * LS + 16 * fq + fr] = t[i];
    } else {
        const int lt = F.tid - 64; const float gl = gcs[63];
        for (int cix = lt; cix < 1024; cix += 448) {
            const int t = cix >> 4, cc = cix & 15; const v4u x = *(const LAS v4u*)(L + OFF_Q + t * 272 + cc * 16); float f[8]; unpack8(x, f); const float e = egs[t];
#pragma unroll
            for (int i = 0; i < 8; ++i) f[i] *= e;
            *(GAS v4u*)(QGg + t * 128 + cc * 8) = pack8(f); }
        for (int cix = lt; cix < 1024; cix += 448) {
            const int dk = cix >> 3, t0 = (cix & 7) * 8; float f[8];
#pragma unroll
            for (int i = 0; i < 8; ++i) f[i] = bf2f(*(const LAS unsigned short*)(L + OFF_K + (t0 + i) * 272 + dk * 2)) * __expf(gl - gcs[t0 + i]);
            *(GAS v4u*)(KDTg + dk * 64 + t0) = pack8(f); }
        if (lt == 0) GLg[ci] = __expf(gl);
    }
    __syncthreads();
    if (F.wave < 2) {
        const int pp = F.wave, rb = 16 * (2 * pp + 1), cb = 16 * (2 * pp); f32x4 acc = (f32x4){0.f, 0.f, 0.f, 0.f};
#pragma unroll
        for (int kk = 0; kk < 4; ++kk) acc = __builtin_amdgcn_mfma_f32_16x16x4f32(Lm[(rb + fr) * LS + cb + 4 * kk + fq], Tm[(cb + 4 * kk + fq) * LS + cb + fr], acc, 0, 0, 0);
#pragma unroll
        for (int r = 0; r < 4; ++r) Xm[pp * 576 + (4 * fq + r) * 36 + fr] = acc[r];
    }
    __syncthreads();
    if (F.wave < 2) {
        const int pp = F.wave, rb = 16 * (2 * pp + 1), cb = 16 * (2 * pp); f32x4 acc = (f32x4){0.f, 0.f, 0.f, 0.f};
#pragma unroll
        for (int kk = 0; kk < 4; ++kk) acc = __builtin_amdgcn_mfma_f32_16x16x4f32(Tm[(rb + fr) * LS + rb + 4 * kk + fq], Xm[pp * 576 + (4 * kk + fq) * 36 + fr], acc, 0, 0, 0);
#pragma unroll
        for (int r = 0; r < 4; ++r) Tm[(rb + 4 * fq + r) * LS + cb + fr] = -acc[r];
    }
    __syncthreads();
    if (F.wave < 4) {
        const int bi = F.wave >> 1, bj = F.wave & 1; f32x4 acc = (f32x4){0.f, 0.f, 0.f, 0.f};
#pragma unroll
        for (int kk = 0; kk < 8; ++kk) acc = __builtin_amdgcn_mfma_f32_16x16x4f32(Lm[(32 + 16 * bi + fr) * LS + 4 * kk + fq], Tm[(4 * kk + fq) * LS + 16 * bj + fr], acc, 0, 0, 0);
#pragma unroll
        for (int r = 0; r < 4; ++r) Xm[(16 * bi + 4 * fq + r) * 36 + 16 * bj + fr] = acc[r];
    }
    __syncthreads();
    if (F.wave < 4) {
        const int bi = F.wave >> 1, bj = F.wave & 1; f32x4 acc = (f32x4){0.f, 0.f, 0.f, 0.f};
#pragma unroll
        for (int kk = 0; kk < 8; ++kk) acc = __builtin_amdgcn_mfma_f32_16x16x4f32(Tm[(32 + 16 * bi + fr) * LS + 32 + 4 * kk + fq], Xm[(4 * kk + fq) * 36 + 16 * bj + fr], acc, 0, 0, 0);
#pragma unroll
        for (int r = 0; r < 4; ++r) Tm[(32 + 16 * bi + 4 * fq + r) * LS + 16 * bj + fr] = -acc[r];
    }
    __syncthreads();
    {
        const int i = F.tid >> 3, j0 = (F.tid & 7) * 8; const f32x4 a = *(const LAS f32x4*)(Tm + i * LS + j0), bq = *(const LAS f32x4*)(Tm + i * LS + j0 + 4);
        v4u w; w.x = pk2(a[0], a[1]); w.y = pk2(a[2], a[3]); w.z = pk2(bq[0], bq[1]); w.w = pk2(bq[2], bq[3]);
        *(LAS v4u*)(L + OFF_T + i * 144 + j0 * 2) = w;
    }
    __syncthreads();
#pragma unroll 1
    for (int x = 0; x < 8; ++x) {
        const int tile = F.wave * 8 + x, which = tile >> 5, ti = (tile >> 3) & 3, td = tile & 7;
        const LAS unsigned char* ap = L + OFF_T + (ti * 16 + fr) * 144 + fq * 16; const LAS unsigned char* bp = L + (which ? OFF_KBGT : OFF_VBT) + (td * 16 + fr) * 144 + fq * 16;
        f32x4 acc = (f32x4){0.f, 0.f, 0.f, 0.f};
#pragma unroll
        for (int kk = 0; kk < 2; ++kk) acc = __builtin_amdgcn_mfma_f32_16x16x32_bf16(lds_frag16(ap + kk * 64), lds_frag16(bp + kk * 64), acc, 0, 0, 0);
        const int d = td * 16 + fr;
#pragma unroll
        for (int r = 0; r < 4; ++r) { const int i = ti * 16 + 4 * fq + r;
            if (which == 0) Ug[i * 128 + d] = acc[r]; else Wg[i * 128 + d] = (bf16)(pk2(acc[r], 0.f) & 0xffffu); }
    }
    __syncthreads();
}

constexpr int SC_OW = 0, SC_OQG = 16384, SC_OKDT = 32768, SC_OQK = 49152, SC_OU = 57344, SC_BUF = 61440;
__device__ __forceinline__ void scan_issue(const Args& A, Frame& F, int ci, int sl, LAS unsigned char* dst) {
    const unsigned char* Wg = A.ws + WS_W + (size_t)ci * 16384; const unsigned char* QGg = A.ws + WS_QG + (size_t)ci * 16384;
    const unsigned char* KDTg = A.ws + WS_KDT + (size_t)ci * 16384; const unsigned char* QKg = A.ws + WS_QK + (size_t)ci * 8192; const unsigned char* Ug = A.ws + WS_U + (size_t)ci * 32768 + sl * 64;
#pragma unroll
    for (int j = 0; j < 9; ++j) {
        const int pi = (F.wave - 1) + 7 * j;
        if (pi < 60) {
            const unsigned char* src;
            if (pi < 32) { const int i = (pi & 15) * 64 + F.lane, r = i >> 4, c = (i & 15) ^ (r & 15); src = (pi < 16 ? Wg : QGg) + r * 256 + c * 16; }
            else if (pi < 56) { const int i = (pi < 48 ? pi - 32 : pi - 48) * 64 + F.lane, r = i >> 3, c = (i & 7) ^ ((r >> 1) & 7); src = (pi < 48 ? KDTg : QKg) + r * 128 + c * 16; }
            else { const int i = (pi - 56) * 64 + F.lane, r = i >> 2, c = i & 3; src = Ug + r * 512 + c * 16; }
            __builtin_amdgcn_global_load_lds((const unsigned*)src, (LAS unsigned*)(dst + pi * 1024), 16, 0, 0);
        }
    }
}
__device__ __forceinline__ bf16x8 frag2(const LAS unsigned char* p0, const LAS unsigned char* p1) { const v2u lo = *(const LAS v2u*)p0, hi = *(const LAS v2u*)p1; v4u w; w.x = lo.x; w.y = lo.y; w.z = hi.x; w.w = hi.y; return __builtin_bit_cast(bf16x8, w); }
__device__ __forceinline__ bf16x8 frag256(const LAS unsigned char* tile, int row, int kstep, int fq) { const int c = 4 * kstep + (fq >> 1), sw = row & 15; const LAS unsigned char* rp = tile + row * 256 + 8 * (fq & 1); return frag2(rp + ((c ^ sw) << 4), rp + (((c + 2) ^ sw) << 4)); }
__device__ __forceinline__ bf16x8 frag128(const LAS unsigned char* tile, int row, int kstep, int fq) { const int c = 4 * kstep + (fq >> 1), sw = (row >> 1) & 7; const LAS unsigned char* rp = tile + row * 128 + 8 * (fq & 1); return frag2(rp + ((c ^ sw) << 4), rp + (((c + 2) ^ sw) << 4)); }
__device__ __forceinline__ bf16x8 pack_pair(const pg8::f32x4& a, const pg8::f32x4& b) { v4u w; w.x = pk2(a[0], a[1]); w.y = pk2(a[2], a[3]); w.z = pk2(b[0], b[1]); w.w = pk2(b[2], b[3]); return __builtin_bit_cast(bf16x8, w); }
__device__ __forceinline__ void scan_unit(const Args& A, Frame& F, int b, int h, int sl) {
    using pg8::f32x4;
    LAS unsigned char* L = F.lds + RING_OFF;
    const int ci0 = (b * NH + h) * 32; const int fr = F.lane & 15, fq = F.lane >> 4;
    float* Og = (float*)(A.ws + WS_RE); const float* GLg = (const float*)(A.ws + WS_GL);
    if (F.wave > 0) { scan_issue(A, F, ci0, sl, L); scan_issue(A, F, ci0 + 1, sl, L + SC_BUF); asm volatile("s_waitcnt vmcnt(9)" ::: "memory"); }
    __builtin_amdgcn_s_barrier(); asm volatile("" ::: "memory");
    f32x4 S[8];
#pragma unroll
    for (int i = 0; i < 8; ++i) S[i] = (f32x4){0.f, 0.f, 0.f, 0.f};
    float gl = GLg[ci0];
#pragma unroll 1
    for (int n = 0; n < 32; ++n) {
        if (F.wave == 0) {
            const LAS unsigned char* B = L + (n & 1) * SC_BUF;
            const float gln = GLg[ci0 + (n < 31 ? n + 1 : n)];
            bf16x8 Sb[4];
#pragma unroll
            for (int kk = 0; kk < 4; ++kk) Sb[kk] = pack_pair(S[2 * kk], S[2 * kk + 1]);
            f32x4 vn[4];
#pragma unroll
            for (int tb = 0; tb < 4; ++tb) { f32x4 p1 = (f32x4){0.f, 0.f, 0.f, 0.f};
#pragma unroll
                for (int kk = 0; kk < 4; ++kk) p1 = __builtin_amdgcn_mfma_f32_16x16x32_bf16(frag256(B + SC_OW, 16 * tb + fr, kk, fq), Sb[kk], p1, 0, 0, 0);
#pragma unroll
                for (int r = 0; r < 4; ++r) vn[tb][r] = *(const LAS float*)(B + SC_OU + (16 * tb + 4 * fq + r) * 64 + fr * 4) - p1[r]; }
            bf16x8 Vb[2]; Vb[0] = pack_pair(vn[0], vn[1]); Vb[1] = pack_pair(vn[2], vn[3]);
            const size_t orow = (size_t)(b * SEQ + n * 64);
#pragma unroll
            for (int blk = 0; blk < 8; ++blk) { f32x4 s = S[blk] * gl;
#pragma unroll
                for (int kt = 0; kt < 2; ++kt) s = __builtin_amdgcn_mfma_f32_16x16x32_bf16(frag128(B + SC_OKDT, 16 * blk + fr, kt, fq), Vb[kt], s, 0, 0, 0);
                S[blk] = s; }
#pragma unroll
            for (int tb = 0; tb < 4; ++tb) { f32x4 o = (f32x4){0.f, 0.f, 0.f, 0.f};
#pragma unroll
                for (int kk = 0; kk < 4; ++kk) o = __builtin_amdgcn_mfma_f32_16x16x32_bf16(frag256(B + SC_OQG, 16 * tb + fr, kk, fq), Sb[kk], o, 0, 0, 0);
#pragma unroll
                for (int kt = 0; kt < 2; ++kt) o = __builtin_amdgcn_mfma_f32_16x16x32_bf16(frag128(B + SC_OQK, 16 * tb + fr, kt, fq), Vb[kt], o, 0, 0, 0);
#pragma unroll
                for (int r = 0; r < 4; ++r) Og[(orow + 16 * tb + 4 * fq + r) * 512 + h * 128 + sl * 16 + fr] = o[r]; }
            gl = gln;
            asm volatile("s_waitcnt lgkmcnt(0)" ::: "memory");
        } else {
            asm volatile("s_waitcnt vmcnt(0)" ::: "memory");
        }
        __builtin_amdgcn_s_barrier(); asm volatile("" ::: "memory");
        if (F.wave > 0 && n + 2 < 32) scan_issue(A, F, ci0 + n + 2, sl, L + (n & 1) * SC_BUF);
    }
    if (F.wave == 0) {
        float* od = A.out + OUT_DLP + (size_t)(b * NH + h) * DKV * DKV;
#pragma unroll
        for (int blk = 0; blk < 8; ++blk)
#pragma unroll
            for (int r = 0; r < 4; ++r) od[(16 * blk + 4 * fq + r) * DKV + sl * 16 + fr] = S[blk][r];
    }
    asm volatile("s_waitcnt vmcnt(0) lgkmcnt(0)" ::: "memory"); __builtin_amdgcn_s_barrier(); asm volatile("" ::: "memory");
}
__device__ __forceinline__ void delta_sample_seq(const Args& A, Frame& F, int s) {
    const bf16* QC = (const bf16*)(A.ws + WS_RC); const float* BG = (const float*)(A.ws + WS_BG); float* Og = (float*)(A.ws + WS_RE);
    const size_t row = (size_t)MP + s;
    LAS float* qs = (LAS float*)(F.lds + RING_OFF); LAS float* ks = qs + 128; LAS float* red = qs + 256;
    const int dv = F.tid & 127, grp = F.tid >> 7;
    const float* S0b = A.in[I_SDELTA] + (size_t)s * NH * DKV * DKV + (size_t)(grp * 32) * DKV + dv; float* Sob = A.out + OUT_DLS + (size_t)s * NH * DKV * DKV + (size_t)(grp * 32) * DKV + dv;
    float s0[32], s1[32];
#pragma unroll
    for (int i = 0; i < 32; ++i) s0[i] = S0b[(size_t)i * DKV];
#pragma unroll 1
    for (int h = 0; h < NH; ++h) {
        if (h + 1 < NH) {
#pragma unroll
            for (int i = 0; i < 32; ++i) s1[i] = S0b[(size_t)(h + 1) * DKV * DKV + (size_t)i * DKV]; }
        if (F.tid < 128) { qs[F.tid] = bf2f(QC[row * QKVN + h * 128 + F.tid]); ks[F.tid] = bf2f(QC[row * QKVN + 512 + h * 128 + F.tid]); }
        const float v = bf2f(QC[row * QKVN + 1024 + h * 128 + dv]);
        const float beta = BG[row * 8 + h], eg = __expf(BG[row * 8 + 4 + h]);
        __syncthreads();
        float part = 0.f;
#pragma unroll
        for (int i = 0; i < 32; ++i) part += ks[grp * 32 + i] * s0[i];
        red[grp * 128 + dv] = part;
        __syncthreads();
        const float kS = (red[dv] + red[128 + dv]) + (red[256 + dv] + red[384 + dv]);
        const float vnew = beta * (v - eg * kS);
        __syncthreads();
        float po = 0.f;
#pragma unroll
        for (int i = 0; i < 32; ++i) { const float sn = eg * s0[i] + ks[grp * 32 + i] * vnew; Sob[(size_t)h * DKV * DKV + (size_t)i * DKV] = sn; po += qs[grp * 32 + i] * sn; }
        red[grp * 128 + dv] = po;
        __syncthreads();
        if (F.tid < 128) Og[row * 512 + h * 128 + dv] = (red[dv] + red[128 + dv]) + (red[256 + dv] + red[384 + dv]);
        __syncthreads();
#pragma unroll
        for (int i = 0; i < 32; ++i) s0[i] = s1[i];
    }
}

__device__ __forceinline__ void ogate_row(const Args& A, Frame& F, int m, const pg8::f32x4& n0, const pg8::f32x4& n1) {
    const bf16* PB = (const bf16*)(A.ws + WS_RA); bf16* CD = (bf16*)(A.ws + WS_RB); const float* Og = (const float*)(A.ws + WS_RE); const int ch0 = 8 * F.lane;
    const f32x4 o0 = *(const GAS f32x4*)(Og + (size_t)m * 512 + ch0), o1 = *(const GAS f32x4*)(Og + (size_t)m * 512 + ch0 + 4);
    const v4u zz = *(const GAS v4u*)(PB + (size_t)m * PBLD + 2048 + ch0); float z[8]; unpack8(zz, z);
    float ss = (o0[0] * o0[0] + o0[1] * o0[1]) + (o0[2] * o0[2] + o0[3] * o0[3]) + (o1[0] * o1[0] + o1[1] * o1[1]) + (o1[2] * o1[2] + o1[3] * o1[3]);
    ss += __shfl_xor(ss, 1); ss += __shfl_xor(ss, 2); ss += __shfl_xor(ss, 4); ss += __shfl_xor(ss, 8);
    const float rstd = 1.f / sqrtf(ss * (1.f / 128.f) + RMS_EPS);
    float d[8];
#pragma unroll
    for (int i = 0; i < 4; ++i) { d[i] = o0[i] * rstd * n0[i] * silu(z[i]); d[4 + i] = o1[i] * rstd * n1[i] * silu(z[4 + i]); }
    *(GAS v4u*)(CD + (size_t)m * DM + 512 + ch0) = pack8(d);
}
__device__ __forceinline__ void ogate_phase(const Args& A, Frame& F, int blk, int nblk) {
    const int gw = blk * NWAVES + F.wave, NGW = nblk * NWAVES; const int ch0 = 8 * F.lane;
    const f32x4 n0 = *(const f32x4*)(A.in[I_DNN] + (ch0 & 127)), n1 = *(const f32x4*)(A.in[I_DNN] + (ch0 & 127) + 4);
    for (int m = gw; m < MP; m += NGW) ogate_row(A, F, m, n0, n1);
}
__device__ __forceinline__ void sample_mixer(const Args& A, Frame& F, int s) {
    conv_sample(A, F, s);
    VM_WAIT(); __syncthreads();
    delta_sample_seq(A, F, s);
    VM_WAIT(); __syncthreads();
    if (F.wave == 0) { const int ch0 = 8 * F.lane; const f32x4 n0 = *(const f32x4*)(A.in[I_DNN] + (ch0 & 127)), n1 = *(const f32x4*)(A.in[I_DNN] + (ch0 & 127) + 4); ogate_row(A, F, MP + s, n0, n1); }
}

__device__ __forceinline__ void attn_issue(const Args& A, Frame& F, int st, int b, int h, LAS unsigned char* slot) {
    const bf16* KB = (const bf16*)(A.ws + WS_KB); const bf16* VT = (const bf16*)(A.ws + WS_VT);
#pragma unroll
    for (int it = 0; it < 4; ++it) {
        const int idx = it * 512 + F.tid; const bf16* src;
        if (st < 4) { const int r = idx >> 5, p = idx & 31, c = p ^ (r & 15); src = KB + (size_t)(b * NMEM + 64 * st + r) * DM + h * MHD + 8 * c; }
        else { const int r = idx >> 3, p = idx & 7, c = p ^ ((r >> 1) & 7); src = VT + (size_t)(h * MHD + r) * (NB * NMEM) + b * NMEM + 64 * (st - 4) + 8 * c; }
        __builtin_amdgcn_global_load_lds((const unsigned*)src, (LAS unsigned*)(slot + it * 8192 + F.wave * 1024), 16, 0, 0);
    }
}
__device__ __forceinline__ void attn_unit(const Args& A, Frame& F, int rt, int h) {
    using pg8::f32x4;
    const int b = rt >> 4; const int fr = F.lane & 15, fq = F.lane >> 4;
    const bf16* Q = (const bf16*)(A.ws + WS_RB); bf16* AO = (bf16*)(A.ws + WS_RD);
    const size_t qoff = (size_t)(rt * 128 + F.wave * 16 + fr) * DM + h * MHD;
    const bf16* qrow = Q + qoff; bf16* orow = AO + qoff;
    LAS unsigned char* L = F.lds + RING_OFF;
    bf16x8 qf[8];
#pragma unroll
    for (int ks = 0; ks < 8; ++ks) qf[ks] = *(const GAS bf16x8*)(qrow + 32 * ks + 8 * fq);
    attn_issue(A, F, 0, b, h, L); attn_issue(A, F, 1, b, h, L + 32768);
    f32x4 sacc[16];
#pragma unroll
    for (int st = 0; st < 4; ++st) {
        asm volatile("s_waitcnt vmcnt(4)" ::: "memory");
        __builtin_amdgcn_s_barrier(); asm volatile("" ::: "memory");
        attn_issue(A, F, st + 2, b, h, L + ((st + 2) & 3) * 32768);
        const LAS unsigned char* slot = L + (st & 3) * 32768;
#pragma unroll
        for (int kbl = 0; kbl < 4; ++kbl) { f32x4 acc = (f32x4){0.f, 0.f, 0.f, 0.f}; const int row = 16 * kbl + fr;
#pragma unroll
            for (int ks = 0; ks < 8; ++ks) { const bf16x8 a = *(const LAS bf16x8*)(slot + row * 512 + (((4 * ks + fq) ^ (row & 15)) << 4)); acc = __builtin_amdgcn_mfma_f32_16x16x32_bf16(a, qf[ks], acc, 0, 0, 0); }
            sacc[4 * st + kbl] = acc; }
    }
    float mx = -3.0e38f;
#pragma unroll
    for (int kb = 0; kb < 16; ++kb)
#pragma unroll
        for (int i = 0; i < 4; ++i) mx = fmaxf(mx, sacc[kb][i]);
    mx = fmaxf(mx, __shfl_xor(mx, 16)); mx = fmaxf(mx, __shfl_xor(mx, 32));
    float lsum = 0.f; bf16x8 pb[8];
#pragma unroll
    for (int kb = 0; kb < 16; ++kb)
#pragma unroll
        for (int i = 0; i < 4; ++i) { const float p = __builtin_amdgcn_exp2f(sacc[kb][i] - mx); sacc[kb][i] = p; lsum += p; }
#pragma unroll
    for (int s = 0; s < 8; ++s) pb[s] = pack_pair(sacc[2 * s], sacc[2 * s + 1]);
    lsum += __shfl_xor(lsum, 16); lsum += __shfl_xor(lsum, 32);
    f32x4 oacc[16];
#pragma unroll
    for (int db = 0; db < 16; ++db) oacc[db] = (f32x4){0.f, 0.f, 0.f, 0.f};
#pragma unroll
    for (int st = 4; st < 8; ++st) {
        if (st + 1 < 8) asm volatile("s_waitcnt vmcnt(4)" ::: "memory"); else asm volatile("s_waitcnt vmcnt(0)" ::: "memory");
        __builtin_amdgcn_s_barrier(); asm volatile("" ::: "memory");
        if (st + 2 < 8) attn_issue(A, F, st + 2, b, h, L + ((st + 2) & 3) * 32768);
        const LAS unsigned char* slot = L + (st & 3) * 32768; const int t = st - 4;
#pragma unroll
        for (int db = 0; db < 16; ++db) { const int row = 16 * db + fr; const int sw = (row >> 1) & 7;
#pragma unroll
            for (int s2 = 0; s2 < 2; ++s2) { const int c = 4 * s2 + (fq >> 1);
                const v2u lo = *(const LAS v2u*)(slot + row * 128 + ((c ^ sw) << 4) + 8 * (fq & 1)), hi = *(const LAS v2u*)(slot + row * 128 + (((c + 2) ^ sw) << 4) + 8 * (fq & 1));
                v4u aw; aw.x = lo.x; aw.y = lo.y; aw.z = hi.x; aw.w = hi.y;
                oacc[db] = __builtin_amdgcn_mfma_f32_16x16x32_bf16(__builtin_bit_cast(bf16x8, aw), pb[2 * t + s2], oacc[db], 0, 0, 0); } }
    }
    const float inv = 1.f / lsum;
#pragma unroll
    for (int db = 0; db < 16; ++db) { v2u w; w.x = pk2(oacc[db][0] * inv, oacc[db][1] * inv); w.y = pk2(oacc[db][2] * inv, oacc[db][3] * inv); *(GAS v2u*)(orow + 16 * db + 4 * fq) = w; }
    LDS_WAIT(); __builtin_amdgcn_s_barrier(); asm volatile("" ::: "memory");
}
__device__ __forceinline__ void attn_sample(const Args& A, Frame& F, int s, int h) {
    const bf16* qrow = (const bf16*)(A.ws + WS_RB) + (size_t)(MP + s) * DM + h * MHD; bf16* orow = (bf16*)(A.ws + WS_RD) + (size_t)(MP + s) * DM + h * MHD;
    const int g = F.lane >> 4, dl = F.lane & 15;
    const float* Kc = A.in[I_CMK] + (size_t)s * NMEM * DM + h * MHD + (size_t)(32 * F.wave + g) * DM + 4 * dl;
    const float* Vc = A.in[I_CMV] + (size_t)s * NMEM * DM + h * MHD + (size_t)(32 * F.wave + g) * DM + 4 * dl;
    LAS float* pl = (LAS float*)(F.lds + RING_OFF); LAS float* wred = pl + 256; LAS float* ored = pl + 512;
    f32x4 kv[8][4];
#pragma unroll
    for (int it = 0; it < 8; ++it)
#pragma unroll
        for (int i = 0; i < 4; ++i) kv[it][i] = *(const GAS f32x4*)(Kc + (size_t)(4 * it) * DM + 64 * i);
    f32x4 q[4];
#pragma unroll
    for (int i = 0; i < 4; ++i) { const v2u x = *(const GAS v2u*)(qrow + 64 * i + 4 * dl); q[i] = (f32x4){bflo(x.x), bfhi(x.x), bflo(x.y), bfhi(x.y)}; }
    __builtin_amdgcn_sched_barrier(0);
    float myscore = -3.0e38f;
#pragma unroll
    for (int it = 0; it < 8; ++it) { float d = 0.f;
#pragma unroll
        for (int i = 0; i < 4; ++i) d += (kv[it][i][0] * q[i][0] + kv[it][i][1] * q[i][1]) + (kv[it][i][2] * q[i][2] + kv[it][i][3] * q[i][3]);
        d += __shfl_xor(d, 1); d += __shfl_xor(d, 2); d += __shfl_xor(d, 4); d += __shfl_xor(d, 8);
        if (dl == it) myscore = d; }
#pragma unroll
    for (int it = 0; it < 8; ++it)
#pragma unroll
        for (int i = 0; i < 4; ++i) kv[it][i] = *(const GAS f32x4*)(Vc + (size_t)(4 * it) * DM + 64 * i);
    const float m = wave_max(myscore);
    if (F.lane == 0) wred[F.wave] = m;
    __syncthreads();
    float gm = wred[0];
#pragma unroll
    for (int i = 1; i < 8; ++i) gm = fmaxf(gm, wred[i]);
    const float p = (dl < 8) ? __builtin_amdgcn_exp2f(myscore - gm) : 0.f;
    if (dl < 8) pl[32 * F.wave + 4 * dl + g] = p;
    const float ws_ = wave_sum(p);
    if (F.lane == 0) wred[8 + F.wave] = ws_;
    __syncthreads();
    float tot = 0.f;
#pragma unroll
    for (int i = 0; i < 8; ++i) tot += wred[8 + i];
    f32x4 acc[4];
#pragma unroll
    for (int i = 0; i < 4; ++i) acc[i] = (f32x4){0.f, 0.f, 0.f, 0.f};
#pragma unroll
    for (int it = 0; it < 8; ++it) { const float pi = pl[32 * F.wave + 4 * it + g];
#pragma unroll
        for (int i = 0; i < 4; ++i) acc[i] = acc[i] + kv[it][i] * pi; }
#pragma unroll
    for (int i = 0; i < 4; ++i)
#pragma unroll
        for (int e = 0; e < 4; ++e) { float v = acc[i][e]; v += __shfl_xor(v, 16); v += __shfl_xor(v, 32); acc[i][e] = v; }
    if (g == 0) {
#pragma unroll
        for (int i = 0; i < 4; ++i) *(LAS f32x4*)(ored + F.wave * 256 + 64 * i + 4 * dl) = acc[i]; }
    __syncthreads();
    if (F.tid < 256) { float o = 0.f;
#pragma unroll
        for (int w = 0; w < 8; ++w) o += ored[w * 256 + F.tid];
        orow[F.tid] = (bf16)(pk2(o / tot, 0.f) & 0xffffu); }
    __syncthreads();
}

typedef unsigned v2u_ __attribute__((ext_vector_type(2)));
template <int NKS, class Epi>
__device__ __forceinline__ void small_gemm_item(const Frame& F, const bf16* Arow0, const bf16* Bt, int pn, int j, int rq, const Epi& E) {
    using pg8::f32x4;
    constexpr int K = NKS * 256;
    const int fr = F.lane & 15, fq = F.lane >> 4;
    const bf16* ap = Arow0 + (size_t)(32 * rq + fr) * K + F.wave * (K / 8) + 8 * fq;
    const bf16* b0 = Bt + (size_t)(256 * pn + 16 * j + fr) * K + F.wave * (K / 8) + 8 * fq; const bf16* b1 = b0 + (size_t)128 * K;
    bf16x8 a0[NKS], a1[NKS], x0[NKS], x1[NKS];
#pragma unroll
    for (int u = 0; u < NKS; ++u) { a0[u] = *(const GAS bf16x8*)(ap + 32 * u); a1[u] = *(const GAS bf16x8*)(ap + (size_t)16 * K + 32 * u); x0[u] = *(const GAS bf16x8*)(b0 + 32 * u); x1[u] = *(const GAS bf16x8*)(b1 + 32 * u); }
    __builtin_amdgcn_sched_barrier(0);
    f32x4 c00 = (f32x4){0.f, 0.f, 0.f, 0.f}, c01 = c00, c10 = c00, c11 = c00;
#pragma unroll
    for (int u = 0; u < NKS; ++u) {
        c00 = __builtin_amdgcn_mfma_f32_16x16x32_bf16(x0[u], a0[u], c00, 0, 0, 0); c01 = __builtin_amdgcn_mfma_f32_16x16x32_bf16(x1[u], a0[u], c01, 0, 0, 0);
        c10 = __builtin_amdgcn_mfma_f32_16x16x32_bf16(x0[u], a1[u], c10, 0, 0, 0); c11 = __builtin_amdgcn_mfma_f32_16x16x32_bf16(x1[u], a1[u], c11, 0, 0, 0);
    }
    LAS f32x4* red = (LAS f32x4*)(F.lds + RING_OFF);
    red[(F.wave * 4 + 0) * 64 + F.lane] = c00; red[(F.wave * 4 + 1) * 64 + F.lane] = c01; red[(F.wave * 4 + 2) * 64 + F.lane] = c10; red[(F.wave * 4 + 3) * 64 + F.lane] = c11;
    __syncthreads();
    if (F.wave < 2) {
        f32x4 sA = (f32x4){0.f, 0.f, 0.f, 0.f}, sB = sA;
#pragma unroll
        for (int w = 0; w < 8; ++w) { sA = sA + red[(w * 4 + 2 * F.wave) * 64 + F.lane]; sB = sB + red[(w * 4 + 2 * F.wave + 1) * 64 + F.lane]; }
        E(32 * rq + 16 * F.wave + fr, pn, j, fq, sA, sB);
    }
    __syncthreads();
}
__device__ __forceinline__ v2u_ pk4(const pg8::f32x4& a) { v2u_ w; w.x = pk2(a[0], a[1]); w.y = pk2(a[2], a[3]); return w; }
struct SEpiIn { bf16* PBs;
    __device__ __forceinline__ void operator()(int m, int pn, int j, int fq, const pg8::f32x4& a, const pg8::f32x4& b) const {
        if (pn < 4) { pg8::f32x4 v;
#pragma unroll
            for (int i = 0; i < 4; ++i) v[i] = a[i] * sigm(b[i]);
            *(GAS v2u_*)(PBs + (size_t)m * PBLD + 128 * pn + 16 * j + 4 * fq) = pk4(v); }
        else { bf16* rp = PBs + (size_t)m * PBLD + 256 * pn - 512 + 16 * j + 4 * fq; *(GAS v2u_*)rp = pk4(a); *(GAS v2u_*)(rp + 128) = pk4(b); }
    } };
template <int MODE> struct SEpiRes { const float* basef; const bf16* baseb; float* outf; bf16* outb; float* ss;
    __device__ __forceinline__ void operator()(int m, int pn, int j, int fq, const pg8::f32x4& a, const pg8::f32x4& b) const {
        const size_t off = (size_t)m * DM + 256 * pn + 16 * j + 4 * fq;
        pg8::f32x4 b0, b1;
        if (MODE == 0) { b0 = *(const GAS pg8::f32x4*)(basef + off); b1 = *(const GAS pg8::f32x4*)(basef + off + 128); }
        else { const v2u_ w0 = *(const GAS v2u_*)(baseb + off), w1 = *(const GAS v2u_*)(baseb + off + 128); b0 = pg8::bf4lo(w0.x, w0.y); b1 = pg8::bf4lo(w1.x, w1.y); }
        const pg8::f32x4 v0 = a + b0, v1 = b + b1;
        if (MODE == 2) { *(GAS pg8::f32x4*)(outf + off) = v0; *(GAS pg8::f32x4*)(outf + off + 128) = v1; }
        else { *(GAS v2u_*)(outb + off) = pk4(v0); *(GAS v2u_*)(outb + off + 128) = pk4(v1); }
        float s = (v0[0] * v0[0] + v0[1] * v0[1]) + (v0[2] * v0[2] + v0[3] * v0[3]) + (v1[0] * v1[0] + v1[1] * v1[1]) + (v1[2] * v1[2] + v1[3] * v1[3]);
        s += __shfl_xor(s, 16); s += __shfl_xor(s, 32);
        if (fq == 0) atomicAdd(ss + m, s);
    } };
struct SEpiQ { bf16* Qs; const float* ss; float c2;
    __device__ __forceinline__ void operator()(int m, int pn, int j, int fq, const pg8::f32x4& a, const pg8::f32x4& b) const {
        const float rs = __builtin_amdgcn_rsqf(ss[m] * (1.f / 1024.f) + RMS_EPS) * c2; bf16* rp = Qs + (size_t)m * DM + 256 * pn + 16 * j + 4 * fq;
        *(GAS v2u_*)rp = pk4(a * rs); *(GAS v2u_*)(rp + 128) = pk4(b * rs);
    } };
struct SEpiGU { bf16* Ts; const float* ss;
    __device__ __forceinline__ void operator()(int m, int pn, int j, int fq, const pg8::f32x4& a, const pg8::f32x4& b) const {
        const float rs = __builtin_amdgcn_rsqf(ss[m] * (1.f / 1024.f) + RMS_EPS); pg8::f32x4 v;
#pragma unroll
        for (int i = 0; i < 4; ++i) v[i] = silu(a[i] * rs) * (b[i] * rs);
        *(GAS v2u_*)(Ts + (size_t)m * DFF + 128 * pn + 16 * j + 4 * fq) = pk4(v);
    } };

__device__ __forceinline__ void final_norm_phase(const Args& A, Frame& F) {
    const int gw = F.vcu * NWAVES + F.wave, NGW = F.G * NWAVES; const float* ss = (const float*)(F.ctl + CW_SS3);
    f32x4 gn[4];
#pragma unroll
    for (int j = 0; j < 4; ++j) gn[j] = *(const f32x4*)(A.in[I_NF] + 256 * j + 4 * F.lane);
    for (int m = MP + gw; m < MV; m += NGW) {
        GAS f32x4* xr = (GAS f32x4*)(A.out + (size_t)m * DM) + F.lane;
        const float rstd = 1.f / sqrtf(ss[m] * (1.f / DM) + RMS_EPS);
#pragma unroll
        for (int j = 0; j < 4; ++j) { const f32x4 v = xr[64 * j]; xr[64 * j] = v * rstd * gn[j]; }
    }
}

__global__ void __launch_bounds__(NWAVES * 64, 2) hymba_fwd(Args args) {
    extern __shared__ __attribute__((aligned(16))) unsigned char lds[];
    Frame F;
    F.lds = (LAS unsigned char*)lds;
    F.MISC = (volatile LAS unsigned*)(F.lds + MISC_OFF);
    F.tid = threadIdx.x; F.lane = F.tid & 63; F.wave = __builtin_amdgcn_readfirstlane(F.tid >> 6);
    F.G = gridDim.x; { const int bx = blockIdx.x; F.vcu = (F.G % 8 == 0) ? (bx % 8) * (F.G / 8) + bx / 8 : bx; }
    F.ctl = (gu32*)(args.ws + WS_CTL);
    const Args& A = args;
    for (int u = F.tid; u < (LDS_BYTES - LDSCTL_OFF) / 4; u += NWAVES * 64) ((LAS unsigned*)(F.lds + LDSCTL_OFF))[u] = 0u;
    __syncthreads();
#if MK_PER_PHASE
#define GRID_BAR() do { } while (0)
#else
    XcdBarrier bar = xcd_barrier_post((unsigned*)(F.ctl + CW_BAR) + args.li * XCD_BAR_WORDS, F.MISC + 8);
#define GRID_BAR() xcd_barrier(bar)
#endif
#if 1
    const int lo = args.ph_lo, hi = args.ph_hi;
    const bool rep = (args.li != 0);
#define REPK(k) (rep && lo == (k))
#ifdef ONLY_PH
#define IN(k) ((k) == ONLY_PH && lo <= (k) && (k) < hi)
#else
#define IN(k) (lo <= (k) && (k) < hi)
#endif
#else
#define REPK(k) false
#define IN(k) true
#endif
#define BOTH(k) (IN(k) && IN((k) + 1))
#define PH_PTRS unsigned char* const ws = args.ws; bf16* const RA = (bf16*)(ws + WS_RA); bf16* const RB = (bf16*)(ws + WS_RB); bf16* const RC = (bf16*)(ws + WS_RC); \
    bf16* const AO = (bf16*)(ws + WS_RD); bf16* const X1B = (bf16*)(ws + WS_RE); \
    float* const SS1 = (float*)(ws + WS_CTL) + CW_SS1; float* const SS2 = (float*)(ws + WS_CTL) + CW_SS2; float* const SS3 = (float*)(ws + WS_CTL) + CW_SS3; float* const SSD = (float*)(ws + WS_CTL) + 163840; \
    (void)RA; (void)RB; (void)RC; (void)AO; (void)X1B; (void)SS1; (void)SS2; (void)SS3; (void)SSD;

    if (IN(0)) { p0_prologue(A, F); if (BOTH(0)) GRID_BAR(); }
    if (IN(1)) { PH_PTRS
        { pg8::Gemm g{RB, (const bf16*)(ws + WS_WIN), MP, 3072, DM}; pg8::StaticOrder S; S.init(MP, 3072, F.G, (int)blockIdx.x);
          pg8::EpiIn E{RA};
          pg8::gemm_phase<pg8::EpiIn, pg8::StaticOrder, true, true>(F.lds + RING_OFF, g, S, E); }
        { const SEpiIn E{RA + (size_t)MP * PBLD};
          for (int i = F.G - 1 - (int)blockIdx.x; i < 96 * 4; i += F.G) small_gemm_item<4>(F, RB + (size_t)MP * DM, (const bf16*)(ws + WS_WIN), i >> 5, (i >> 2) & 7, i & 3, E); }
        if (BOTH(1)) GRID_BAR();
    }
    if (IN(2)) {
        for (int it = F.vcu; it < 256; it += F.G) { const int b = it >> 5, tile = it & 31;
#ifdef PROBE_PH
            if (!(args.pad & 1))
#endif
            conv_tile(A, F, b, tile);
            VM_WAIT(); __syncthreads();
#ifdef PROBE_PH
            if (!(args.pad & 2))
#endif
            _Pragma("unroll 1") for (int h = 0; h < NH; ++h) d1_chunk(A, F, (b * NH + h) * 32 + tile); }
#ifdef PROBE_PH
        if (!(args.pad & 4))
#endif
        for (int s = F.G - 1 - F.vcu; s < DEC; s += F.G) sample_mixer(A, F, s);
        if (BOTH(2)) GRID_BAR();
    }
    if (IN(3)) { PH_PTRS
        for (int u = F.vcu; u < 256; u += F.G) scan_unit(A, F, u >> 5, (u >> 3) & 3, u & 7);
        { const SEpiRes<0> SE{A.in[I_XS], nullptr, nullptr, X1B + (size_t)MP * DM, (REPK(3) ? SSD : SS1) + MP};
          for (int i = F.G - 1 - (int)blockIdx.x; i < 32 * 4; i += F.G) small_gemm_item<4>(F, RB + (size_t)MP * DM, (const bf16*)(ws + WS_WOUT), i >> 5, (i >> 2) & 7, i & 3, SE); }
        if (BOTH(3)) GRID_BAR();
    }
    if (IN(4)) { PH_PTRS
        if ((int)blockIdx.x < 64 && F.G > 64) {
            pg8::Gemm g{(const bf16*)(ws + WS_MEMN), (const bf16*)(ws + WS_WMKV), NB * NMEM, 2048, DM}; pg8::StaticOrder S; S.init(NB * NMEM, 2048, 64, (int)blockIdx.x);
            pg8::EpiKV E{A.out + OUT_MKP, A.out + OUT_MVP, (bf16*)(ws + WS_KB), (bf16*)(ws + WS_VT)};
            pg8::gemm_phase<pg8::EpiKV, pg8::StaticOrder, true, true>(F.lds + RING_OFF, g, S, E);
        } else ogate_phase(A, F, (int)blockIdx.x - 64, F.G - 64);
        { const SEpiQ SE{RB + (size_t)MP * DM, SS1 + MP, ATT_C2};
          for (int i = F.G - 1 - (int)blockIdx.x; i < 32 * 4; i += F.G) small_gemm_item<4>(F, X1B + (size_t)MP * DM, (const bf16*)(ws + WS_WMQ), i >> 5, (i >> 2) & 7, i & 3, SE); }
        if (BOTH(4)) GRID_BAR();
    }
    if (IN(5)) { PH_PTRS
        const bool stream_first = (((int)blockIdx.x >> 3) & 1) != 0;
        if (stream_first) { _Pragma("unroll 1") for (int it = F.vcu; it < DEC * NH; it += F.G) attn_sample(A, F, it >> 2, it & 3); }
        { pg8::Gemm g{RB, (const bf16*)(ws + WS_WOUT), MP, DM, DM}; pg8::StaticOrder S; S.init(MP, DM, F.G, (int)blockIdx.x);
          pg8::EpiRes<true> E{A.in[I_XP], nullptr, X1B, REPK(5) ? SSD : SS1};
          pg8::gemm_phase<pg8::EpiRes<true>, pg8::StaticOrder, true, true>(F.lds + RING_OFF, g, S, E); }
        if (!stream_first) { _Pragma("unroll 1") for (int it = F.vcu; it < DEC * NH; it += F.G) attn_sample(A, F, it >> 2, it & 3); }
        if (BOTH(5)) GRID_BAR();
    }
    if (IN(6)) { PH_PTRS
        pg8::Gemm g{X1B, (const bf16*)(ws + WS_WMQ), MP, DM, DM}; pg8::StaticOrder S; S.init(MP, DM, F.G, (int)blockIdx.x);
        pg8::EpiQ E{RB, SS1, ATT_C2};
        pg8::gemm_phase<pg8::EpiQ, pg8::StaticOrder, true, true>(F.lds + RING_OFF, g, S, E);
        { pg8::Unit u; _Pragma("unroll 1") for (int i = 0; i < 2 * 64; ++i) { if (!S.next(i >> 1, u)) break; attn_unit(A, F, 2 * u.pm + (i & 1), u.pn); } }
        { const SEpiRes<1> SE{nullptr, X1B + (size_t)MP * DM, nullptr, RC + (size_t)MP * DM, (REPK(6) ? SSD : SS2) + MP};
          for (int i = F.G - 1 - (int)blockIdx.x; i < 32 * 4; i += F.G) small_gemm_item<4>(F, AO + (size_t)MP * DM, (const bf16*)(ws + WS_WMO), i >> 5, (i >> 2) & 7, i & 3, SE); }
        if (BOTH(6)) GRID_BAR();
    }
    if (IN(7)) { PH_PTRS
        pg8::Gemm g{AO, (const bf16*)(ws + WS_WMO), MP, DM, DM}; pg8::StaticOrder S; S.init(MP, DM, F.G, (int)blockIdx.x);
        pg8::EpiRes<false> E{nullptr, X1B, RC, REPK(7) ? SSD : SS2};
        pg8::gemm_phase<pg8::EpiRes<false>, pg8::StaticOrder, true, true>(F.lds + RING_OFF, g, S, E);
        { const SEpiGU SE{RA + (size_t)MP * DFF, SS2 + MP};
          for (int i = F.G - 1 - (int)blockIdx.x; i < 176 * 4; i += F.G) small_gemm_item<4>(F, RC + (size_t)MP * DM, (const bf16*)(ws + WS_WGU), i >> 5, (i >> 2) & 7, i & 3, SE); }
        if (BOTH(7)) GRID_BAR();
    }
    if (IN(8)) { PH_PTRS
        pg8::Gemm g{RC, (const bf16*)(ws + WS_WGU), MP, 2 * DFF, DM}; pg8::StaticOrder S; S.init(MP, 2 * DFF, F.G, (int)blockIdx.x);
        pg8::EpiGU E{RA, SS2};
        pg8::gemm_phase<pg8::EpiGU, pg8::StaticOrder, true, true>(F.lds + RING_OFF, g, S, E);
        { const SEpiRes<2> SE{nullptr, RC + (size_t)MP * DM, A.out + (size_t)MP * DM, nullptr, (REPK(8) ? SSD : SS3) + MP};
          for (int i = F.G - 1 - (int)blockIdx.x; i < 32 * 4; i += F.G) small_gemm_item<11>(F, RA + (size_t)MP * DFF, (const bf16*)(ws + WS_WDN), i >> 5, (i >> 2) & 7, i & 3, SE); }
        if (BOTH(8)) GRID_BAR();
    }
    if (IN(9)) { PH_PTRS
        final_norm_phase(A, F);
        pg8::Gemm g{RA, (const bf16*)(ws + WS_WDN), MP, DM, DFF}; pg8::StaticOrder S; S.init(MP, DM, F.G, (int)blockIdx.x);
        pg8::EpiResNorm E{RC, A.out, A.in[I_NF], (float*)(ws + WS_XBUF), (unsigned*)(ws + WS_CTL) + CW_PANEL, (unsigned*)(ws + WS_CTL) + CW_TMO};
        pg8::gemm_phase<pg8::EpiResNorm, pg8::StaticOrder, false, true>(F.lds + RING_OFF, g, S, E);
    }
#undef IN
#undef BOTH
}

extern "C" void kernel_launch(void* const* d_in, const int* in_sizes, int n_in, void* d_out, int out_size, void* d_ws, size_t ws_size, hipStream_t stream) {
    static int grid = 0;
    if (grid == 0) {
        if (n_in != 30 || in_sizes[0] != MP * DM || (size_t)out_size != OUT_END || ws_size < WS_END) {
            fprintf(stderr, "kernel_launch: unexpected shapes: n_in %d, in0 %d, out %d, ws %zu (need >= %zu); nothing launched\n", n_in, n_in > 0 ? in_sizes[0] : -1, out_size, ws_size, (size_t)WS_END); grid = -1; return; }
        int dev = 0, cus = 0, per_cu = 0;
        if (hipGetDevice(&dev) != hipSuccess || hipDeviceGetAttribute(&cus, hipDeviceAttributeMultiprocessorCount, dev) != hipSuccess) { fprintf(stderr, "kernel_launch: device query failed\n"); grid = -1; return; }
        if (hipFuncSetAttribute((const void*)hymba_fwd, hipFuncAttributeMaxDynamicSharedMemorySize, LDS_BYTES) != hipSuccess) { fprintf(stderr, "kernel_launch: hipFuncSetAttribute failed\n"); grid = -1; return; }
        if (hipOccupancyMaxActiveBlocksPerMultiprocessor(&per_cu, (const void*)hymba_fwd, NWAVES * 64, LDS_BYTES) != hipSuccess || per_cu < 1)
            fprintf(stderr, "kernel_launch: note: occupancy query reports %d workgroups per CU\n", per_cu);
        (void)hipGetLastError();
        grid = cus;
        if (grid != 256) { fprintf(stderr, "kernel_launch: built for 256 CUs (one 256x256 unit per workgroup in the fused final-norm phase); found %d; nothing launched\n", grid); grid = -1; return; }
    }
    if (grid < 0) return;
    if (hipMemsetAsync((char*)d_ws + WS_CTL, 0, CTL_ZERO_BYTES, stream) != hipSuccess) { fprintf(stderr, "kernel_launch: hipMemsetAsync failed\n"); return; }
    Args a{};
    for (int i = 0; i < 30; ++i) a.in[i] = (const float*)d_in[i];
    a.out = (float*)d_out; a.ws = (unsigned char*)d_ws;
#if MK_PER_PHASE
    for (int ph = 0; ph < N_PHASES; ++ph) { a.ph_lo = ph; a.ph_hi = ph + 1; a.li = 0;
        hipLaunchKernelGGL(hymba_fwd, dim3(grid), dim3(NWAVES * 64), LDS_BYTES, stream, a); }
#else
#ifdef PROBE_PH
    a.ph_lo = 0; a.ph_hi = PROBE_PH + 1; a.li = 0;
    hipLaunchKernelGGL(hymba_fwd, dim3(grid), dim3(NWAVES * 64), LDS_BYTES, stream, a);
#ifdef PROBE_REPS
    for (int r_ = 0; r_ < PROBE_REPS; ++r_) { a.ph_lo = PROBE_PH; a.ph_hi = PROBE_PH + 1; a.li = 2 + r_; a.pad = PROBE_MODE; hipLaunchKernelGGL(hymba_fwd, dim3(grid), dim3(NWAVES * 64), LDS_BYTES, stream, a); }
#endif
    a.ph_lo = PROBE_PH; a.ph_hi = N_PHASES; a.li = 1; a.pad = 0;
    hipLaunchKernelGGL(hymba_fwd, dim3(grid), dim3(NWAVES * 64), LDS_BYTES, stream, a);
#else
    a.ph_lo = 0; a.ph_hi = N_PHASES; a.li = 0;
    hipLaunchKernelGGL(hymba_fwd, dim3(grid), dim3(NWAVES * 64), LDS_BYTES, stream, a);
#endif
#endif
    const hipError_t le = hipPeekAtLastError();
    if (le != hipSuccess) fprintf(stderr, "kernel_launch: launch failed: %s\n", hipGetErrorName(le));
}
```

Baseline: 881.9 us.

## Rebalance conv/short-conv waves, split scan across two waves, move memory KV GEMM into scan phase

Replaces shuffle-based wave reductions with DPP row reductions plus readlane. The conv tile now gives waves 0-3 the depthwise conv (two channel passes with prefetch) and waves 4+ the short conv, so the two run concurrently. The delta-rule scan uses two compute waves per unit, each on its own value slice, and only 128 blocks run it. Blocks 128-191 run the memory K/V projection GEMM during the scan phase instead of the ogate phase, and the sample residual output goes to a workspace buffer before the final norm. This is meant to fill idle CUs during the scan and cut reduction latency, at the cost of a fixed block-count assumption and less parallel work per scan unit.

New measurement: 865.7 us. Within noise of the previous version (-1.8%).

```diff
diff --git a/kernel.hip b/kernel.hip
--- a/kernel.hip
+++ b/kernel.hip
@@ -411,16 +411,12 @@
 __device__ __forceinline__ float bfhi(unsigned w) { return __uint_as_float(w & 0xffff0000u); }
 __device__ __forceinline__ void unpack8(const v4u& w, float (&f)[8]) { f[0] = bflo(w.x); f[1] = bfhi(w.x); f[2] = bflo(w.y); f[3] = bfhi(w.y); f[4] = bflo(w.z); f[5] = bfhi(w.z); f[6] = bflo(w.w); f[7] = bfhi(w.w); }
 __device__ __forceinline__ v4u pack8(const float (&f)[8]) { v4u w; w.x = pk2(f[0], f[1]); w.y = pk2(f[2], f[3]); w.z = pk2(f[4], f[5]); w.w = pk2(f[6], f[7]); return w; }
-__device__ __forceinline__ float wave_sum(float v) {
-#pragma unroll
-    for (int o = 1; o < 64; o <<= 1) v += __shfl_xor(v, o);
-    return v;
-}
-__device__ __forceinline__ float wave_max(float v) {
-#pragma unroll
-    for (int o = 1; o < 64; o <<= 1) v = fmaxf(v, __shfl_xor(v, o));
-    return v;
-}
+template <int CTRL> __device__ __forceinline__ float dppf(float v) { return __int_as_float(__builtin_amdgcn_update_dpp(0, __float_as_int(v), CTRL, 0xf, 0xf, true)); }
+__device__ __forceinline__ float row16_sum(float v) { v += dppf<0xB1>(v); v += dppf<0x4E>(v); v += dppf<0x141>(v); v += dppf<0x140>(v); return v; }
+__device__ __forceinline__ float row16_max(float v) { v = fmaxf(v, dppf<0xB1>(v)); v = fmaxf(v, dppf<0x4E>(v)); v = fmaxf(v, dppf<0x141>(v)); v = fmaxf(v, dppf<0x140>(v)); return v; }
+__device__ __forceinline__ float rdl(float v, int l) { return __int_as_float(__builtin_amdgcn_readlane(__float_as_int(v), l)); }
+__device__ __forceinline__ float wave_sum(float v) { v = row16_sum(v); return (rdl(v, 0) + rdl(v, 16)) + (rdl(v, 32) + rdl(v, 48)); }
+__device__ __forceinline__ float wave_max(float v) { v = row16_max(v); return fmaxf(fmaxf(rdl(v, 0), rdl(v, 16)), fmaxf(rdl(v, 32), rdl(v, 48))); }
 
 #define XB_TMO      128
 #define XB_XCNT(j)  (256  + 64 * (j))
@@ -613,7 +609,7 @@
 #pragma unroll
               for (int i = 0; i < 2; ++i) { const float send = b4 ? r4[i] : r4[2 + i], keep = b4 ? r4[2 + i] : r4[i]; q2[i] = keep + __shfl_xor(send, 16); }
               { const float send = b3 ? q2[0] : q2[1], keep = b3 ? q2[1] : q2[0]; z = keep + __shfl_xor(send, 8); }
-              z += __shfl_xor(z, 4); z += __shfl_xor(z, 2); z += __shfl_xor(z, 1); }
+              z += dppf<0xB1>(z); z += dppf<0x4E>(z); z += dppf<0x141>(z); }
             { const float xs = z + mydtb;
               const float sp = xs > 20.f ? xs : (xs < -15.f ? __expf(xs) : __logf(1.f + __expf(xs)));
               const float val = (cidx < 4) ? __builtin_amdgcn_rcpf(1.f + __expf(-z)) : -myea * sp;
@@ -640,97 +636,111 @@
     }
 }
 
+typedef float f32x2v __attribute__((ext_vector_type(2)));
+__device__ __forceinline__ void short_conv_part(const Args& A, Frame& F, int b, int t0, int p, int oz) {
+    const bf16* PB = (const bf16*)(A.ws + WS_RA); bf16* QC = (bf16*)(A.ws + WS_RC);
+    __builtin_amdgcn_sched_barrier(0);
+    const int ch0 = 512 * p + 8 * F.lane + oz;
+    float wsc[4][8];
+#pragma unroll
+    for (int j = 0; j < 4; ++j) { const f32x4 a = *(const f32x4*)(A.in[I_SCW] + j * QKVN + ch0), bb = *(const f32x4*)(A.in[I_SCW] + j * QKVN + ch0 + 4);
+#pragma unroll
+        for (int i = 0; i < 4; ++i) { wsc[j][i] = a[i]; wsc[j][4 + i] = bb[i]; } }
+    float win[3][8];
+#pragma unroll
+    for (int j = 0; j < 3; ++j) { const int tk = t0 - 3 + j; const int tkc = tk < 0 ? 0 : tk;
+        const v4u x = *(const GAS v4u*)(PB + (size_t)(b * SEQ + tkc) * PBLD + 512 + ch0); unpack8(x, win[j]);
+#pragma unroll
+        for (int i = 0; i < 8; ++i) win[j][i] = (tk >= 0) ? win[j][i] : 0.f; }
+#pragma unroll
+    for (int tt = 0; tt < 8; ++tt) {
+        float cur[8]; { const v4u x = *(const GAS v4u*)(PB + (size_t)(b * SEQ + t0 + tt) * PBLD + 512 + ch0); unpack8(x, cur); }
+        float y[8]; float ss = 0.f;
+#pragma unroll
+        for (int i = 0; i < 8; ++i) { const float a = wsc[0][i] * win[0][i] + wsc[1][i] * win[1][i] + wsc[2][i] * win[2][i] + wsc[3][i] * cur[i]; y[i] = silu(a); ss += y[i] * y[i]; }
+        if (p < 2) { ss = row16_sum(ss);
+            const float sc = __builtin_amdgcn_rsqf(ss + 1e-6f) * (p == 0 ? 0.08838834764831845f : 1.f);
+#pragma unroll
+            for (int i = 0; i < 8; ++i) y[i] *= sc; }
+        *(GAS v4u*)(QC + (size_t)(b * SEQ + t0 + tt) * QKVN + ch0) = pack8(y);
+#pragma unroll
+        for (int i = 0; i < 8; ++i) { win[0][i] = win[1][i]; win[1][i] = win[2][i]; win[2][i] = cur[i]; }
+    }
+}
 __device__ __forceinline__ void conv_tile(const Args& A, Frame& F, int b, int tile) {
-    const bf16* PB = (const bf16*)(A.ws + WS_RA); bf16* CD = (bf16*)(A.ws + WS_RB); bf16* QC = (bf16*)(A.ws + WS_RC);
+    const bf16* PB = (const bf16*)(A.ws + WS_RA); bf16* CD = (bf16*)(A.ws + WS_RB);
     int oz; asm volatile("v_mov_b32 %0, 0" : "=v"(oz));
-    const int c = F.tid + oz; const int row0 = b * SEQ + tile * 64;
+    const int row0 = b * SEQ + tile * 64;
     LAS float* Y = (LAS float*)(F.lds + RING_OFF);
-    {
-        float w[CW];
-#pragma unroll
-        for (int j = 0; j < CW; ++j) w[j] = A.in[I_CONVW][j * CC + c];
-        const float bias = A.in[I_CONVB][c];
-        float uv[46];
+    if (F.wave < 4) {
         const unsigned rb = (unsigned)(b * SEQ + tile * 64);
-#pragma unroll
-        for (int i = 0; i < 30; ++i) { const int tk = tile * 64 - 30 + i; const unsigned tkc = tk < 0 ? 0u : (unsigned)tk; const float vv = bf2f(PB[(unsigned)(b * SEQ + tkc) * (unsigned)PBLD + (unsigned)c]); uv[i] = (tk >= 0) ? vv : 0.f; }
 #pragma unroll 1
-        for (int seg = 0; seg < 4; ++seg) {
-#pragma unroll
-            for (int i = 0; i < 16; ++i) uv[30 + i] = bf2f(PB[(rb + (unsigned)(seg * 16 + i)) * (unsigned)PBLD + (unsigned)c]);
-#pragma unroll
-            for (int t = 0; t < 16; ++t) { float a = bias;
-#pragma unroll
-                for (int j = 0; j < CW; ++j) a += w[j] * uv[t + j];
-                Y[(seg * 16 + t) * CC + c] = a; }
-#pragma unroll
-            for (int i = 0; i < 30; ++i) uv[i] = uv[i + 16];
-        }
-    }
-    __syncthreads();
-    {
+        for (int pass = (A.pad & 8) ? 2 : 0; pass < 2; ++pass) {
+            const int c = F.tid + 256 * pass + oz;
+            float w[CW];
+#pragma unroll
+            for (int j = 0; j < CW; ++j) w[j] = A.in[I_CONVW][j * CC + c];
+            const float bias = A.in[I_CONVB][c];
+            float u[38]; float nx[8];
+#pragma unroll
+            for (int i = 0; i < 30; ++i) { const int tk = tile * 64 - 30 + i; const unsigned tkc = tk < 0 ? 0u : (unsigned)tk; const float vv = bf2f(PB[(unsigned)(b * SEQ + tkc) * (unsigned)PBLD + (unsigned)c]); u[i] = (tk >= 0) ? vv : 0.f; }
+#pragma unroll
+            for (int i = 0; i < 8; ++i) nx[i] = bf2f(PB[(rb + (unsigned)i) * (unsigned)PBLD + (unsigned)c]);
+#pragma unroll 1
+            for (int seg = 0; seg < 8; ++seg) {
+#pragma unroll
+                for (int i = 0; i < 8; ++i) u[30 + i] = nx[i];
+                if (seg < 7) {
+#pragma unroll
+                    for (int i = 0; i < 8; ++i) nx[i] = bf2f(PB[(rb + (unsigned)(seg * 8 + 8 + i)) * (unsigned)PBLD + (unsigned)c]); }
+#pragma unroll
+                for (int t = 0; t < 8; ++t) { float a = bias;
+#pragma unroll
+                    for (int j = 0; j < CW; ++j) a += w[j] * u[t + j];
+                    Y[(seg * 8 + t) * CC + c] = a; }
+#pragma unroll
+                for (int i = 0; i < 30; ++i) u[i] = u[i + 8];
+            }
+        }
+    } else {
+        const int t0 = tile * 64 + 16 * (F.wave - 4);
+        _Pragma("unroll 1") for (int q = (A.pad & 32) ? 4 : 0; q < 4; ++q) short_conv_part(A, F, b, t0 + 8 * (q & 1), q >> 1, oz);
+    }
+    __syncthreads();
+    if (F.wave < 4) {
         const int ch0 = 8 * F.lane + oz;
         const f32x4 g0 = *(const f32x4*)(A.in[I_LNG] + ch0), g1 = *(const f32x4*)(A.in[I_LNG] + ch0 + 4), b0 = *(const f32x4*)(A.in[I_LNB] + ch0), b1 = *(const f32x4*)(A.in[I_LNB] + ch0 + 4);
 #pragma unroll 2
-        for (int tt = 0; tt < 8; ++tt) { const int t = 8 * F.wave + tt;
+        for (int tt = (A.pad & 16) ? 16 : 0; tt < 16; ++tt) { const int t = 16 * F.wave + tt;
             f32x4 y0 = *(const LAS f32x4*)(Y + t * CC + ch0), y1 = *(const LAS f32x4*)(Y + t * CC + ch0 + 4);
             const float mean = wave_sum((y0[0] + y0[1]) + (y0[2] + y0[3]) + (y1[0] + y1[1]) + (y1[2] + y1[3])) * (1.f / CC);
             y0 = y0 - mean; y1 = y1 - mean;
             const float var = wave_sum((y0[0] * y0[0] + y0[1] * y0[1]) + (y0[2] * y0[2] + y0[3] * y0[3]) + (y1[0] * y1[0] + y1[1] * y1[1]) + (y1[2] * y1[2] + y1[3] * y1[3])) * (1.f / CC);
-            const float rstd = 1.f / sqrtf(var + 1e-5f);
+            const float rstd = __builtin_amdgcn_rsqf(var + 1e-5f);
             y0 = y0 * rstd * g0 + b0; y1 = y1 * rstd * g1 + b1;
             float o[8];
 #pragma unroll
             for (int i = 0; i < 4; ++i) { o[i] = silu(y0[i]); o[4 + i] = silu(y1[i]); }
             *(GAS v4u*)(CD + (size_t)(row0 + t) * DM + ch0) = pack8(o); }
-    }
-    if (tile == 31) {
-        float* oc = A.out + OUT_CONVP + (size_t)b * 30 * CC;
-        float tv[30];
-#pragma unroll
-        for (int j = 0; j < 30; ++j) tv[j] = bf2f(PB[(size_t)(b * SEQ + SEQ - 30 + j) * PBLD + c]);
-        __builtin_amdgcn_sched_barrier(0);
-#pragma unroll
-        for (int j = 0; j < 30; ++j) oc[j * CC + c] = tv[j];
-        float* os = A.out + OUT_SCP + (size_t)b * 3 * QKVN;
-        float sv[9];
-#pragma unroll
-        for (int q = 0; q < 9; ++q) { const int e = F.tid + q * (NWAVES * 64); const int j = e / QKVN, ch = e % QKVN; sv[q] = bf2f(PB[(size_t)(b * SEQ + SEQ - 3 + j) * PBLD + 512 + ch]); }
-        __builtin_amdgcn_sched_barrier(0);
-#pragma unroll
-        for (int q = 0; q < 9; ++q) os[F.tid + q * (NWAVES * 64)] = sv[q];
-    }
-    {
-        const int t0 = tile * 64 + 8 * F.wave;
-#pragma unroll 1
-        for (int p = 0; p < 3; ++p) {
-            const int ch0 = 512 * p + 8 * F.lane + oz;
-            float wsc[4][8];
-#pragma unroll
-            for (int j = 0; j < 4; ++j) { const f32x4 a = *(const f32x4*)(A.in[I_SCW] + j * QKVN + ch0), bb = *(const f32x4*)(A.in[I_SCW] + j * QKVN + ch0 + 4);
-#pragma unroll
-                for (int i = 0; i < 4; ++i) { wsc[j][i] = a[i]; wsc[j][4 + i] = bb[i]; } }
-            float win[3][8];
-#pragma unroll
-            for (int j = 0; j < 3; ++j) { const int tk = t0 - 3 + j; const int tkc = tk < 0 ? 0 : tk;
-                const v4u x = *(const GAS v4u*)(PB + (size_t)(b * SEQ + tkc) * PBLD + 512 + ch0); unpack8(x, win[j]);
-#pragma unroll
-                for (int i = 0; i < 8; ++i) win[j][i] = (tk >= 0) ? win[j][i] : 0.f; }
-#pragma unroll
-            for (int tt = 0; tt < 8; ++tt) {
-                float cur[8]; { const v4u x = *(const GAS v4u*)(PB + (size_t)(b * SEQ + t0 + tt) * PBLD + 512 + ch0); unpack8(x, cur); }
-                float y[8]; float ss = 0.f;
-#pragma unroll
-                for (int i = 0; i < 8; ++i) { const float a = wsc[0][i] * win[0][i] + wsc[1][i] * win[1][i] + wsc[2][i] * win[2][i] + wsc[3][i] * cur[i]; y[i] = silu(a); ss += y[i] * y[i]; }
-                if (p < 2) { ss += __shfl_xor(ss, 1); ss += __shfl_xor(ss, 2); ss += __shfl_xor(ss, 4); ss += __shfl_xor(ss, 8);
-                    const float sc = (1.f / sqrtf(ss + 1e-6f)) * (p == 0 ? 0.08838834764831845f : 1.f);
-#pragma unroll
-                    for (int i = 0; i < 8; ++i) y[i] *= sc; }
-                *(GAS v4u*)(QC + (size_t)(b * SEQ + t0 + tt) * QKVN + ch0) = pack8(y);
-#pragma unroll
-                for (int i = 0; i < 8; ++i) { win[0][i] = win[1][i]; win[1][i] = win[2][i]; win[2][i] = cur[i]; }
-            }
-        }
+        if (tile == 31) {
+            const int c = 2 * F.tid;
+            float* oc = A.out + OUT_CONVP + (size_t)b * 30 * CC;
+            unsigned tv[30];
+#pragma unroll
+            for (int j = 0; j < 30; ++j) tv[j] = *(const GAS unsigned*)(PB + (size_t)(b * SEQ + SEQ - 30 + j) * PBLD + c);
+            __builtin_amdgcn_sched_barrier(0);
+#pragma unroll
+            for (int j = 0; j < 30; ++j) *(f32x2v*)(oc + j * CC + c) = (f32x2v){bflo(tv[j]), bfhi(tv[j])};
+            float* os = A.out + OUT_SCP + (size_t)b * 3 * QKVN;
+            unsigned sv[9];
+#pragma unroll
+            for (int q = 0; q < 9; ++q) { const int e = 2 * (F.tid + q * 256); const int j = e / QKVN, ch = e % QKVN; sv[q] = *(const GAS unsigned*)(PB + (size_t)(b * SEQ + SEQ - 3 + j) * PBLD + 512 + ch); }
+            __builtin_amdgcn_sched_barrier(0);
+#pragma unroll
+            for (int q = 0; q < 9; ++q) *(f32x2v*)(os + 2 * (F.tid + q * 256)) = (f32x2v){bflo(sv[q]), bfhi(sv[q])};
+        }
+    } else {
+        _Pragma("unroll 1") for (int q = (A.pad & 32) ? 2 : 0; q < 2; ++q) short_conv_part(A, F, b, tile * 64 + 16 * (F.wave - 4) + 8 * q, 2, oz);
     }
     __syncthreads();
 }
@@ -782,7 +792,7 @@
 #pragma unroll
             for (int j = 0; j < 3; ++j) a += A.in[I_SCW][j * QKVN + ch0 + i] * win[j][i];
             a += A.in[I_SCW][3 * QKVN + ch0 + i] * cur[i]; y[i] = silu(a); ss += y[i] * y[i]; }
-        if (p < 2) { ss += __shfl_xor(ss, 1); ss += __shfl_xor(ss, 2); ss += __shfl_xor(ss, 4); ss += __shfl_xor(ss, 8);
+        if (p < 2) { ss = row16_sum(ss);
             const float sc = (1.f / sqrtf(ss + 1e-6f)) * (p == 0 ? 0.08838834764831845f : 1.f);
 #pragma unroll
             for (int i = 0; i < 8; ++i) y[i] *= sc; }
@@ -936,18 +946,18 @@
     __syncthreads();
 }
 
-constexpr int SC_OW = 0, SC_OQG = 16384, SC_OKDT = 32768, SC_OQK = 49152, SC_OU = 57344, SC_BUF = 61440;
-__device__ __forceinline__ void scan_issue(const Args& A, Frame& F, int ci, int sl, LAS unsigned char* dst) {
+constexpr int SC_OW = 0, SC_OQG = 16384, SC_OKDT = 32768, SC_OQK = 49152, SC_OU = 57344, SC_BUF = 65536, SC_NS = 2;
+__device__ __forceinline__ void scan_issue(const Args& A, Frame& F, int ci, int sl0, LAS unsigned char* dst) {
     const unsigned char* Wg = A.ws + WS_W + (size_t)ci * 16384; const unsigned char* QGg = A.ws + WS_QG + (size_t)ci * 16384;
-    const unsigned char* KDTg = A.ws + WS_KDT + (size_t)ci * 16384; const unsigned char* QKg = A.ws + WS_QK + (size_t)ci * 8192; const unsigned char* Ug = A.ws + WS_U + (size_t)ci * 32768 + sl * 64;
-#pragma unroll
-    for (int j = 0; j < 9; ++j) {
-        const int pi = (F.wave - 1) + 7 * j;
-        if (pi < 60) {
+    const unsigned char* KDTg = A.ws + WS_KDT + (size_t)ci * 16384; const unsigned char* QKg = A.ws + WS_QK + (size_t)ci * 8192; const unsigned char* Ug = A.ws + WS_U + (size_t)ci * 32768 + sl0 * 64;
+#pragma unroll
+    for (int j = 0; j < 11; ++j) {
+        const int pi = (F.wave - SC_NS) + (NWAVES - SC_NS) * j;
+        if (pi < 56 + 4 * SC_NS) {
             const unsigned char* src;
             if (pi < 32) { const int i = (pi & 15) * 64 + F.lane, r = i >> 4, c = (i & 15) ^ (r & 15); src = (pi < 16 ? Wg : QGg) + r * 256 + c * 16; }
             else if (pi < 56) { const int i = (pi < 48 ? pi - 32 : pi - 48) * 64 + F.lane, r = i >> 3, c = (i & 7) ^ ((r >> 1) & 7); src = (pi < 48 ? KDTg : QKg) + r * 128 + c * 16; }
-            else { const int i = (pi - 56) * 64 + F.lane, r = i >> 2, c = i & 3; src = Ug + r * 512 + c * 16; }
+            else { const int i = ((pi - 56) & 3) * 64 + F.lane, r = i >> 2, c = i & 3; src = Ug + ((pi - 56) >> 2) * 64 + r * 512 + c * 16; }
             __builtin_amdgcn_global_load_lds((const unsigned*)src, (LAS unsigned*)(dst + pi * 1024), 16, 0, 0);
         }
     }
@@ -956,12 +966,13 @@
 __device__ __forceinline__ bf16x8 frag256(const LAS unsigned char* tile, int row, int kstep, int fq) { const int c = 4 * kstep + (fq >> 1), sw = row & 15; const LAS unsigned char* rp = tile + row * 256 + 8 * (fq & 1); return frag2(rp + ((c ^ sw) << 4), rp + (((c + 2) ^ sw) << 4)); }
 __device__ __forceinline__ bf16x8 frag128(const LAS unsigned char* tile, int row, int kstep, int fq) { const int c = 4 * kstep + (fq >> 1), sw = (row >> 1) & 7; const LAS unsigned char* rp = tile + row * 128 + 8 * (fq & 1); return frag2(rp + ((c ^ sw) << 4), rp + (((c + 2) ^ sw) << 4)); }
 __device__ __forceinline__ bf16x8 pack_pair(const pg8::f32x4& a, const pg8::f32x4& b) { v4u w; w.x = pk2(a[0], a[1]); w.y = pk2(a[2], a[3]); w.z = pk2(b[0], b[1]); w.w = pk2(b[2], b[3]); return __builtin_bit_cast(bf16x8, w); }
-__device__ __forceinline__ void scan_unit(const Args& A, Frame& F, int b, int h, int sl) {
+__device__ __forceinline__ void scan_unit(const Args& A, Frame& F, int b, int h, int sl0) {
     using pg8::f32x4;
     LAS unsigned char* L = F.lds + RING_OFF;
     const int ci0 = (b * NH + h) * 32; const int fr = F.lane & 15, fq = F.lane >> 4;
     float* Og = (float*)(A.ws + WS_RE); const float* GLg = (const float*)(A.ws + WS_GL);
-    if (F.wave > 0) { scan_issue(A, F, ci0, sl, L); scan_issue(A, F, ci0 + 1, sl, L + SC_BUF); asm volatile("s_waitcnt vmcnt(9)" ::: "memory"); }
+    const int sl = sl0 + F.wave;
+    if (F.wave >= SC_NS) { scan_issue(A, F, ci0, sl0, L); scan_issue(A, F, ci0 + 1, sl0, L + SC_BUF); asm volatile("s_waitcnt vmcnt(10)" ::: "memory"); }
     __builtin_amdgcn_s_barrier(); asm volatile("" ::: "memory");
     f32x4 S[8];
 #pragma unroll
@@ -969,8 +980,8 @@
     float gl = GLg[ci0];
 #pragma unroll 1
     for (int n = 0; n < 32; ++n) {
-        if (F.wave == 0) {
-            const LAS unsigned char* B = L + (n & 1) * SC_BUF;
+        if (F.wave < SC_NS) {
+            const LAS unsigned char* B = L + (n & 1) * SC_BUF; const LAS unsigned char* Ub = B + SC_OU + F.wave * 4096;
             const float gln = GLg[ci0 + (n < 31 ? n + 1 : n)];
             bf16x8 Sb[4];
 #pragma unroll
@@ -981,7 +992,7 @@
 #pragma unroll
                 for (int kk = 0; kk < 4; ++kk) p1 = __builtin_amdgcn_mfma_f32_16x16x32_bf16(frag256(B + SC_OW, 16 * tb + fr, kk, fq), Sb[kk], p1, 0, 0, 0);
 #pragma unroll
-                for (int r = 0; r < 4; ++r) vn[tb][r] = *(const LAS float*)(B + SC_OU + (16 * tb + 4 * fq + r) * 64 + fr * 4) - p1[r]; }
+                for (int r = 0; r < 4; ++r) vn[tb][r] = *(const LAS float*)(Ub + (16 * tb + 4 * fq + r) * 64 + fr * 4) - p1[r]; }
             bf16x8 Vb[2]; Vb[0] = pack_pair(vn[0], vn[1]); Vb[1] = pack_pair(vn[2], vn[3]);
             const size_t orow = (size_t)(b * SEQ + n * 64);
 #pragma unroll
@@ -1003,9 +1014,9 @@
             asm volatile("s_waitcnt vmcnt(0)" ::: "memory");
         }
         __builtin_amdgcn_s_barrier(); asm volatile("" ::: "memory");
-        if (F.wave > 0 && n + 2 < 32) scan_issue(A, F, ci0 + n + 2, sl, L + (n & 1) * SC_BUF);
-    }
-    if (F.wave == 0) {
+        if (F.wave >= SC_NS && n + 2 < 32) scan_issue(A, F, ci0 + n + 2, sl0, L + (n & 1) * SC_BUF);
+    }
+    if (F.wave < SC_NS) {
         float* od = A.out + OUT_DLP + (size_t)(b * NH + h) * DKV * DKV;
 #pragma unroll
         for (int blk = 0; blk < 8; ++blk)
@@ -1057,7 +1068,7 @@
     const f32x4 o0 = *(const GAS f32x4*)(Og + (size_t)m * 512 + ch0), o1 = *(const GAS f32x4*)(Og + (size_t)m * 512 + ch0 + 4);
     const v4u zz = *(const GAS v4u*)(PB + (size_t)m * PBLD + 2048 + ch0); float z[8]; unpack8(zz, z);
     float ss = (o0[0] * o0[0] + o0[1] * o0[1]) + (o0[2] * o0[2] + o0[3] * o0[3]) + (o1[0] * o1[0] + o1[1] * o1[1]) + (o1[2] * o1[2] + o1[3] * o1[3]);
-    ss += __shfl_xor(ss, 1); ss += __shfl_xor(ss, 2); ss += __shfl_xor(ss, 4); ss += __shfl_xor(ss, 8);
+    ss = row16_sum(ss);
     const float rstd = 1.f / sqrtf(ss * (1.f / 128.f) + RMS_EPS);
     float d[8];
 #pragma unroll
@@ -1167,7 +1178,7 @@
     for (int it = 0; it < 8; ++it) { float d = 0.f;
 #pragma unroll
         for (int i = 0; i < 4; ++i) d += (kv[it][i][0] * q[i][0] + kv[it][i][1] * q[i][1]) + (kv[it][i][2] * q[i][2] + kv[it][i][3] * q[i][3]);
-        d += __shfl_xor(d, 1); d += __shfl_xor(d, 2); d += __shfl_xor(d, 4); d += __shfl_xor(d, 8);
+        d = row16_sum(d);
         if (dl == it) myscore = d; }
 #pragma unroll
     for (int it = 0; it < 8; ++it)
@@ -1274,15 +1285,15 @@
     } };
 
 __device__ __forceinline__ void final_norm_phase(const Args& A, Frame& F) {
-    const int gw = F.vcu * NWAVES + F.wave, NGW = F.G * NWAVES; const float* ss = (const float*)(F.ctl + CW_SS3);
+    const int gw = F.vcu * NWAVES + F.wave, NGW = F.G * NWAVES; const float* ss = (const float*)(F.ctl + CW_SS3); const float* X3S = (const float*)(A.ws + WS_X1S);
     f32x4 gn[4];
 #pragma unroll
     for (int j = 0; j < 4; ++j) gn[j] = *(const f32x4*)(A.in[I_NF] + 256 * j + 4 * F.lane);
-    for (int m = MP + gw; m < MV; m += NGW) {
-        GAS f32x4* xr = (GAS f32x4*)(A.out + (size_t)m * DM) + F.lane;
-        const float rstd = 1.f / sqrtf(ss[m] * (1.f / DM) + RMS_EPS);
-#pragma unroll
-        for (int j = 0; j < 4; ++j) { const f32x4 v = xr[64 * j]; xr[64 * j] = v * rstd * gn[j]; }
+    for (int m = gw; m < DEC; m += NGW) {
+        const GAS f32x4* xr = (const GAS f32x4*)(X3S + (size_t)m * DM) + F.lane; GAS f32x4* yr = (GAS f32x4*)(A.out + (size_t)(MP + m) * DM) + F.lane;
+        const float rstd = 1.f / sqrtf(ss[MP + m] * (1.f / DM) + RMS_EPS);
+#pragma unroll
+        for (int j = 0; j < 4; ++j) yr[64 * j] = xr[64 * j] * rstd * gn[j];
     }
 }
 
@@ -1349,17 +1360,20 @@
         if (BOTH(2)) GRID_BAR();
     }
     if (IN(3)) { PH_PTRS
-        for (int u = F.vcu; u < 256; u += F.G) scan_unit(A, F, u >> 5, (u >> 3) & 3, u & 7);
+        if ((int)blockIdx.x < 128) {
+            const int u = ((int)blockIdx.x & 7) * 16 + ((int)blockIdx.x >> 3);
+            scan_unit(A, F, u >> 4, (u >> 2) & 3, 2 * (u & 3));
+        } else if ((int)blockIdx.x < 192) {
+            pg8::Gemm g{(const bf16*)(ws + WS_MEMN), (const bf16*)(ws + WS_WMKV), NB * NMEM, 2048, DM}; pg8::StaticOrder S; S.init(NB * NMEM, 2048, 64, (int)blockIdx.x - 128);
+            pg8::EpiKV E{A.out + OUT_MKP, A.out + OUT_MVP, (bf16*)(ws + WS_KB), (bf16*)(ws + WS_VT)};
+            pg8::gemm_phase<pg8::EpiKV, pg8::StaticOrder, true, true>(F.lds + RING_OFF, g, S, E);
+        }
         { const SEpiRes<0> SE{A.in[I_XS], nullptr, nullptr, X1B + (size_t)MP * DM, (REPK(3) ? SSD : SS1) + MP};
           for (int i = F.G - 1 - (int)blockIdx.x; i < 32 * 4; i += F.G) small_gemm_item<4>(F, RB + (size_t)MP * DM, (const bf16*)(ws + WS_WOUT), i >> 5, (i >> 2) & 7, i & 3, SE); }
         if (BOTH(3)) GRID_BAR();
     }
     if (IN(4)) { PH_PTRS
-        if ((int)blockIdx.x < 64 && F.G > 64) {
-            pg8::Gemm g{(const bf16*)(ws + WS_MEMN), (const bf16*)(ws + WS_WMKV), NB * NMEM, 2048, DM}; pg8::StaticOrder S; S.init(NB * NMEM, 2048, 64, (int)blockIdx.x);
-            pg8::EpiKV E{A.out + OUT_MKP, A.out + OUT_MVP, (bf16*)(ws + WS_KB), (bf16*)(ws + WS_VT)};
-            pg8::gemm_phase<pg8::EpiKV, pg8::StaticOrder, true, true>(F.lds + RING_OFF, g, S, E);
-        } else ogate_phase(A, F, (int)blockIdx.x - 64, F.G - 64);
+        ogate_phase(A, F, F.vcu, F.G);
         { const SEpiQ SE{RB + (size_t)MP * DM, SS1 + MP, ATT_C2};
           for (int i = F.G - 1 - (int)blockIdx.x; i < 32 * 4; i += F.G) small_gemm_item<4>(F, X1B + (size_t)MP * DM, (const bf16*)(ws + WS_WMQ), i >> 5, (i >> 2) & 7, i & 3, SE); }
         if (BOTH(4)) GRID_BAR();
@@ -1394,7 +1408,7 @@
         pg8::Gemm g{RC, (const bf16*)(ws + WS_WGU), MP, 2 * DFF, DM}; pg8::StaticOrder S; S.init(MP, 2 * DFF, F.G, (int)blockIdx.x);
         pg8::EpiGU E{RA, SS2};
         pg8::gemm_phase<pg8::EpiGU, pg8::StaticOrder, true, true>(F.lds + RING_OFF, g, S, E);
-        { const SEpiRes<2> SE{nullptr, RC + (size_t)MP * DM, A.out + (size_t)MP * DM, nullptr, (REPK(8) ? SSD : SS3) + MP};
+        { const SEpiRes<2> SE{nullptr, RC + (size_t)MP * DM, (float*)(ws + WS_X1S), nullptr, (REPK(8) ? SSD : SS3) + MP};
           for (int i = F.G - 1 - (int)blockIdx.x; i < 32 * 4; i += F.G) small_gemm_item<11>(F, RA + (size_t)MP * DFF, (const bf16*)(ws + WS_WDN), i >> 5, (i >> 2) & 7, i & 3, SE); }
         if (BOTH(8)) GRID_BAR();
     }
```
